# Optimization experiments

Hardware: AMD Instinct MI355X
Metric: run time of the kernel (lower is better)

Reference implementation:

```python
"""Hybrid decoder layer: parallel Griffin-style gated merge of two causal token mixers.

x (BATCH, SEQ, D_MODEL) -> pre-RMSNorm -> ONE combined input projection whose columns
are partitioned into [q | k | v | attn SiLU gate | ssm input u | ssm SiLU gate z |
merge-gate logits (2 x D_MODEL)].
  Branch A: sliding-window (128) grouped-query attention, NoPE, per-head QK RMSNorm,
            learned per-head attention sinks, banded 128-blocks; output * SiLU(gate).
  Branch B: S5-style diagonal complex SSM (groups of 16 channels sharing one 64-dim
            complex diagonal state, ZOH, per-group step), associative scan over positions,
            y = Re(C s) + D u, then GELU + GLU; output * SiLU(z).
Each branch is projected to D_MODEL, merged with per-channel sigmoid gates computed
from the normalised input, then one output projection and the residual add.
Output: (BATCH, SEQ, D_MODEL).
"""
import math
import jax, jax.numpy as jnp
from jax import lax
import numpy as np

D_MODEL = 2048
BATCH = 2
SEQ = 4096
DEPTH = 1

HEAD_DIM = 64
N_Q_HEADS = D_MODEL // 128
N_KV_HEADS = 4
Q_PER_KV = N_Q_HEADS // N_KV_HEADS
ATTN_W = N_Q_HEADS * HEAD_DIM
KV_W = N_KV_HEADS * HEAD_DIM
WINDOW = 128
BLOCK = 128
SSM_W = D_MODEL // 2
GROUP = 16
N_GROUPS = SSM_W // GROUP
STATE = 64
IN_SIZES = (ATTN_W, KV_W, KV_W, ATTN_W, SSM_W, SSM_W, D_MODEL, D_MODEL)
IN_W = sum(IN_SIZES)
NORM_EPS = 1e-6


def rms_norm(x, w):
    xf = x.astype(jnp.float32)
    y = xf * lax.rsqrt(jnp.mean(xf * xf, axis=-1, keepdims=True) + NORM_EPS)
    return (y * w.astype(jnp.float32)).astype(x.dtype)


def sliding_window_attention(q, k, v, sinks):
    b, l = q.shape[0], q.shape[1]
    nb = l // BLOCK
    qb = q.reshape(b, nb, BLOCK, N_KV_HEADS, Q_PER_KV, HEAD_DIM)
    kb = k.reshape(b, nb, BLOCK, N_KV_HEADS, HEAD_DIM)
    vb = v.reshape(b, nb, BLOCK, N_KV_HEADS, HEAD_DIM)
    k_prev = jnp.concatenate([jnp.zeros_like(kb[:, :1]), kb[:, :-1]], axis=1)
    v_prev = jnp.concatenate([jnp.zeros_like(vb[:, :1]), vb[:, :-1]], axis=1)
    kk = jnp.concatenate([k_prev, kb], axis=2)
    vv = jnp.concatenate([v_prev, vb], axis=2)
    scale = 1.0 / math.sqrt(HEAD_DIM)
    scores = jnp.einsum('bnqgrd,bnsgd->bngrqs', qb, kk).astype(jnp.float32) * scale
    q_loc = jnp.arange(BLOCK)[:, None] + BLOCK
    k_loc = jnp.arange(2 * BLOCK)[None, :]
    diff = q_loc - k_loc
    k_abs = (jnp.arange(nb)[:, None, None] - 1) * BLOCK + k_loc[None]
    valid = (diff >= 0)[None] & (diff < WINDOW)[None] & (k_abs >= 0)
    scores = jnp.where(valid[None, :, None, None], scores, -1e30)
    sink = jnp.broadcast_to(
        sinks.astype(jnp.float32).reshape(1, 1, N_KV_HEADS, Q_PER_KV, 1, 1),
        scores.shape[:-1] + (1,))
    probs = jax.nn.softmax(jnp.concatenate([scores, sink], axis=-1), axis=-1)[..., :-1]
    out = jnp.einsum('bngrqs,bnsgd->bnqgrd', probs.astype(v.dtype), vv)
    return out.reshape(b, l, ATTN_W)


def s5_ssm(u, A_re, A_im, log_dt, B_re, B_im, C_re, C_im, D_skip):
    dt = jnp.exp(log_dt)[:, None]
    mag = jnp.exp(dt * A_re)
    ab_re = mag * jnp.cos(dt * A_im)
    ab_im = mag * jnp.sin(dt * A_im)
    num_re = ab_re - 1.0
    num_im = ab_im
    den = A_re * A_re + A_im * A_im
    cf_re = (num_re * A_re + num_im * A_im) / den
    cf_im = (num_im * A_re - num_re * A_im) / den
    bu_re = jnp.einsum('blgh,gph->blgp', u, B_re)
    bu_im = jnp.einsum('blgh,gph->blgp', u, B_im)
    b_re = cf_re * bu_re - cf_im * bu_im
    b_im = cf_re * bu_im + cf_im * bu_re
    a_re = jnp.broadcast_to(ab_re, b_re.shape)
    a_im = jnp.broadcast_to(ab_im, b_im.shape)

    def combine(e1, e2):
        a1r, a1i, b1r, b1i = e1
        a2r, a2i, b2r, b2i = e2
        return (a2r * a1r - a2i * a1i,
                a2r * a1i + a2i * a1r,
                a2r * b1r - a2i * b1i + b2r,
                a2r * b1i + a2i * b1r + b2i)

    _, _, s_re, s_im = lax.associative_scan(combine, (a_re, a_im, b_re, b_im), axis=1)
    y = (jnp.einsum('blgp,ghp->blgh', s_re, C_re)
         - jnp.einsum('blgp,ghp->blgh', s_im, C_im)
         + D_skip * u)
    return y


def setup_inputs(seed: int = 0) -> dict:
    key = jax.random.key(seed)
    ks = jax.random.split(key, 20)
    f32 = jnp.float32
    n = jnp.arange(STATE, dtype=f32)
    x = jax.random.normal(ks[0], (BATCH, SEQ, D_MODEL), f32)
    norm_w = 1.0 + 0.02 * jax.random.normal(ks[1], (D_MODEL,), f32)
    w_in = jax.random.normal(ks[2], (D_MODEL, IN_W), f32) * D_MODEL ** -0.5
    q_norm_w = 1.0 + 0.02 * jax.random.normal(ks[3], (HEAD_DIM,), f32)
    k_norm_w = 1.0 + 0.02 * jax.random.normal(ks[4], (HEAD_DIM,), f32)
    sinks = jax.random.normal(ks[5], (N_Q_HEADS,), f32)
    w_attn_proj = jax.random.normal(ks[6], (ATTN_W, D_MODEL), f32) * ATTN_W ** -0.5
    A_re = -0.5 + 0.01 * jax.random.normal(ks[7], (N_GROUPS, STATE), f32)
    A_im = math.pi * n[None, :] + 0.01 * jax.random.normal(ks[8], (N_GROUPS, STATE), f32)
    log_dt = jax.random.uniform(ks[9], (N_GROUPS,), f32, math.log(1e-3), math.log(1e-1))
    b_scale = (2.0 * GROUP) ** -0.5
    B_re = jax.random.normal(ks[10], (N_GROUPS, STATE, GROUP), f32) * b_scale
    B_im = jax.random.normal(ks[11], (N_GROUPS, STATE, GROUP), f32) * b_scale
    c_scale = (2.0 * STATE) ** -0.5
    C_re = jax.random.normal(ks[12], (N_GROUPS, GROUP, STATE), f32) * c_scale
    C_im = jax.random.normal(ks[13], (N_GROUPS, GROUP, STATE), f32) * c_scale
    D_skip = jax.random.normal(ks[14], (N_GROUPS, GROUP), f32)
    w_glu = jax.random.normal(ks[15], (SSM_W, 2 * SSM_W), f32) * SSM_W ** -0.5
    b_glu = 0.01 * jax.random.normal(ks[16], (2 * SSM_W,), f32)
    w_ssm_proj = jax.random.normal(ks[17], (SSM_W, D_MODEL), f32) * SSM_W ** -0.5
    w_out = jax.random.normal(ks[18], (D_MODEL, D_MODEL), f32) * D_MODEL ** -0.5
    return {"x": x, "norm_w": norm_w, "w_in": w_in, "q_norm_w": q_norm_w,
            "k_norm_w": k_norm_w, "sinks": sinks, "w_attn_proj": w_attn_proj,
            "A_re": A_re, "A_im": A_im, "log_dt": log_dt, "B_re": B_re, "B_im": B_im,
            "C_re": C_re, "C_im": C_im, "D_skip": D_skip, "w_glu": w_glu,
            "b_glu": b_glu, "w_ssm_proj": w_ssm_proj, "w_out": w_out}


def reference(x, norm_w, w_in, q_norm_w, k_norm_w, sinks, w_attn_proj, A_re, A_im,
              log_dt, B_re, B_im, C_re, C_im, D_skip, w_glu, b_glu, w_ssm_proj, w_out):
    b, l, _ = x.shape
    split_pts = list(np.cumsum(IN_SIZES)[:-1])
    f32 = jnp.float32
    for _layer in range(DEPTH):
        h = rms_norm(x, norm_w)
        proj = h @ w_in
        q, k, v, a_gate, u, z, g_a, g_s = jnp.split(proj, split_pts, axis=-1)
        q = rms_norm(q.reshape(b, l, N_Q_HEADS, HEAD_DIM), q_norm_w)
        k = rms_norm(k.reshape(b, l, N_KV_HEADS, HEAD_DIM), k_norm_w)
        v = v.reshape(b, l, N_KV_HEADS, HEAD_DIM)
        attn = sliding_window_attention(q, k, v, sinks)
        y_a = (attn * jax.nn.silu(a_gate)) @ w_attn_proj
        u_g = u.reshape(b, l, N_GROUPS, GROUP).astype(f32)
        y_ssm = s5_ssm(u_g, A_re.astype(f32), A_im.astype(f32), log_dt.astype(f32),
                       B_re.astype(f32), B_im.astype(f32), C_re.astype(f32),
                       C_im.astype(f32), D_skip.astype(f32))
        y_ssm = jax.nn.gelu(y_ssm.reshape(b, l, SSM_W)).astype(x.dtype)
        glu_a, glu_b = jnp.split(y_ssm @ w_glu + b_glu, 2, axis=-1)
        y_s = (glu_a * jax.nn.sigmoid(glu_b) * jax.nn.silu(z)) @ w_ssm_proj
        merged = jax.nn.sigmoid(g_a) * y_a + jax.nn.sigmoid(g_s) * y_s
        x = x + merged @ w_out
    return x
```

## Files before the change

kernel.hip:

```cpp
#include <hip/hip_runtime.h>
#include <hip/hip_cooperative_groups.h>
#include <cstdio>
#include <cstdint>
namespace cg = cooperative_groups;
namespace pg8 {
#define PG8_LAS __attribute__((address_space(3)))
typedef unsigned short bf16_t;
typedef short bf16x8 __attribute__((ext_vector_type(8)));
typedef float f32x4 __attribute__((ext_vector_type(4)));
typedef unsigned u32x4 __attribute__((ext_vector_type(4)));
constexpr int BM = 256, BK = 64, HALF = 128, HTB = HALF * BK * 2  , STAGE_BYTES = 8 * HTB, NXCD = 8, WGM = 8;

__host__ __device__ __forceinline__ int lds_byte(int r, int c) { const int st = (r >> 4) * 2 + (c >> 5), rr = r & 15, cc = c & 31, ob = rr * 64 + cc * 2; return st * 1024 + (ob ^ (((ob >> 9) & 1) << 5)); }
__host__ __device__ __forceinline__ void stage_rc(int b, int& R, int& C) { const int st = b / 1024, sb = b % 1024, swz = sb ^ (((sb >> 9) & 1) << 5); R = (st >> 1) * 16 + swz / 64; C = (st & 1) * 32 + (swz % 64) / 2; }
__host__ __device__ __forceinline__ int perm32(int rho) { const int n = rho >> 4, i = rho & 15; return 8 * (i >> 2) + 4 * n + (i & 3); }

struct Unit { int pm, pn; };
struct Gemm { const bf16_t* A; const bf16_t* Bt; int M, N, K; };

struct StaticOrder {
    int nM, nN, nwg, G, c;
    __host__ __device__ void init(int M, int N, int G_, int c_) { nM = M / BM; nN = N / BM; nwg = nM * nN; G = G_; c = c_; }
    __host__ __device__ bool next(int i, Unit& u) const {
        const long L = (long)i * G + c; if (L >= nwg) return false;
        int wgid = (int)L; { const int q = nwg / NXCD, r = nwg % NXCD, xcd = wgid % NXCD, off = wgid / NXCD; wgid = (xcd < r ? xcd * (q + 1) : r * (q + 1) + (xcd - r) * q) + off; }
        const int nig = WGM * nN, gid = wgid / nig, fm = gid * WGM, gsz = (nM - fm) < WGM ? (nM - fm) : WGM;
        u.pm = fm + ((wgid % nig) % gsz); u.pn = (wgid % nig) / gsz; return true;
    }
    __device__ __forceinline__ void a_ready(const Unit&) const {}
    __device__ __forceinline__ void done(const Unit&) const {}
};

__device__ __forceinline__ unsigned cvt_pk_bf16(float lo, float hi) { unsigned r; asm volatile("v_cvt_pk_bf16_f32 %0, %1, %2" : "=v"(r) : "v"(lo), "v"(hi)); return r; }
template <class Epi, class Sched, bool ALIGN_EPI = false, bool SP2 = false>
__device__ __forceinline__ void gemm_phase(PG8_LAS unsigned char* lds, const Gemm g, const Sched& S, const Epi& E) {
    const int tid = threadIdx.x, wid = __builtin_amdgcn_readfirstlane(tid >> 6), lane = tid & 63, wr = wid >> 2, wc = wid & 3, fr = lane & 15, fq = lane >> 4;
    const int K = g.K, nt = K / BK;
    unsigned voffA[2], voffB[2];
#pragma unroll
    for (int i = 0; i < 2; ++i) { int R, C; stage_rc(tid * 16 + i * 8192, R, C); const int Rb = Epi::PERM ? ((R & ~31) + perm32(R & 31)) : R;
        voffA[i] = (unsigned)(R * K + C) * 2u; voffB[i] = (unsigned)(Rb * K + C) * 2u; }
    const size_t kstep = (size_t)(BK * 2);
    const size_t hstep = (size_t)HALF * K * 2;
    const size_t tstep = 2 * hstep;
    const unsigned ldsw = (unsigned)wid * 1024u;
    const int aoff = lds_byte(wr * 64 + fr, fq * 8), boff = lds_byte(wc * 32 + fr, fq * 8);
#define PG8_SA(b, h) (((b) * 2 + (h)) * HTB)
#define PG8_SB(b, h) ((4 + (b) * 2 + (h)) * HTB)
#define PG8_STAGE(bufoff, gbase, voff) do { _Pragma("unroll") for (int _i = 0; _i < 2; ++_i) \
        __builtin_amdgcn_global_load_lds((const unsigned*)((const char*)(gbase) + (voff)[_i]), (PG8_LAS unsigned*)(lds + (bufoff) + ldsw + _i * 8192), 16, 0, 0); } while (0)
#define PG8_LDA(dst, b, h) do { _Pragma("unroll") for (int m = 0; m < 4; ++m) _Pragma("unroll") for (int k = 0; k < 2; ++k) dst[m][k] = *(const PG8_LAS bf16x8*)(lds + PG8_SA(b, h) + aoff + m * 2048 + k * 1024); } while (0)
#define PG8_LDB(dst, b, h) do { _Pragma("unroll") for (int n = 0; n < 2; ++n) _Pragma("unroll") for (int k = 0; k < 2; ++k) dst[n][k] = *(const PG8_LAS bf16x8*)(lds + PG8_SB(b, h) + boff + n * 2048 + k * 1024); } while (0)
#define PG8_MMA(ai, bj, At, Bt) do { __builtin_amdgcn_s_setprio(1); _Pragma("unroll") for (int m = 0; m < 4; ++m) _Pragma("unroll") for (int n = 0; n < 2; ++n) _Pragma("unroll") for (int k = 0; k < 2; ++k) \
        acc[ai][bj][m][n] = __builtin_amdgcn_mfma_f32_16x16x32_bf16(Bt[n][k], At[m][k], acc[ai][bj][m][n], 0, 0, 0); __builtin_amdgcn_s_setprio(0); } while (0)
#define PG8_WAIT_V(n) asm volatile("s_waitcnt vmcnt(" #n ")" ::: "memory")
#define PG8_WAIT_L(n) asm volatile("s_waitcnt lgkmcnt(" #n ")" ::: "memory")
#define PG8_BAR __builtin_amdgcn_s_barrier()
#define PG8_SCHED __builtin_amdgcn_sched_barrier(0)
    Unit cur, nxt; int ui = 0;
    if (!S.next(0, cur)) return;
    f32x4 acc[2][2][4][2];
#pragma unroll
    for (int a = 0; a < 2; ++a)
#pragma unroll
        for (int b = 0; b < 2; ++b)
#pragma unroll
            for (int m = 0; m < 4; ++m)
#pragma unroll
                for (int n = 0; n < 2; ++n) acc[a][b][m][n] = (f32x4){0.f, 0.f, 0.f, 0.f};
    bf16x8 At[4][2], B0[2][2], B1[2][2];
    const char* cA = (const char*)g.A + (size_t)cur.pm * tstep; const char* cB = (const char*)g.Bt + (size_t)cur.pn * tstep;
    S.a_ready(cur);
    if constexpr (SP2) {
        PG8_STAGE(PG8_SB(0, 0), cB, voffB); PG8_STAGE(PG8_SB(0, 1), cB + hstep, voffB); PG8_STAGE(PG8_SA(0, 0), cA, voffA); PG8_STAGE(PG8_SA(0, 1), cA + hstep, voffA);
        if (wr == 1) PG8_BAR;
        PG8_WAIT_V(2); PG8_BAR;
        PG8_STAGE(PG8_SB(1, 0), cB + kstep, voffB); PG8_STAGE(PG8_SA(1, 0), cA + kstep, voffA); PG8_STAGE(PG8_SB(1, 1), cB + hstep + kstep, voffB);
        PG8_WAIT_V(6); PG8_BAR;
    } else {
        PG8_STAGE(PG8_SB(0, 0), cB, voffB); PG8_STAGE(PG8_SA(0, 0), cA, voffA); PG8_STAGE(PG8_SB(0, 1), cB + hstep, voffB); PG8_STAGE(PG8_SA(0, 1), cA + hstep, voffA);
        if (wr == 1) PG8_BAR;
        PG8_WAIT_V(4); PG8_BAR;
        PG8_STAGE(PG8_SB(1, 0), cB + kstep, voffB); PG8_STAGE(PG8_SA(1, 0), cA + kstep, voffA); PG8_STAGE(PG8_SB(1, 1), cB + hstep + kstep, voffB);
        PG8_WAIT_V(6); PG8_BAR;
    }
    for (;;) {
        const bool has_next = S.next(ui + 1, nxt);
        const char* nA = has_next ? (const char*)g.A + (size_t)nxt.pm * tstep : cA; const char* nB = has_next ? (const char*)g.Bt + (size_t)nxt.pn * tstep : cB;
        for (int t = 0; t < nt; t += 2) {
            const bool last = (t == nt - 2);
            const char* a1 = cA + (size_t)(t + 1) * kstep;
            const char* a2 = last ? nA : cA + (size_t)(t + 2) * kstep; const char* b2 = last ? nB : cB + (size_t)(t + 2) * kstep;
            const char* a3 = a2 + kstep; const char* b3 = b2 + kstep;
            if (last && has_next) S.a_ready(nxt);
            if constexpr (SP2) {
            PG8_LDB(B0, 0, 0); PG8_LDB(B1, 0, 1); PG8_SCHED; PG8_LDA(At, 0, 0); PG8_STAGE(PG8_SA(1, 1), a1 + hstep, voffA);
            PG8_WAIT_V(8); PG8_WAIT_L(0); PG8_BAR; PG8_MMA(0, 0, At, B0); PG8_MMA(0, 1, At, B1); PG8_BAR; PG8_SCHED;
            PG8_LDA(At, 0, 1); PG8_STAGE(PG8_SB(0, 0), b2, voffB); PG8_STAGE(PG8_SB(0, 1), b2 + hstep, voffB); PG8_STAGE(PG8_SA(0, 0), a2, voffA);
            PG8_WAIT_V(8); PG8_WAIT_L(0); PG8_BAR; PG8_MMA(1, 0, At, B0); PG8_MMA(1, 1, At, B1); PG8_BAR; PG8_SCHED;
            PG8_LDB(B0, 1, 0); PG8_LDB(B1, 1, 1); PG8_SCHED; PG8_LDA(At, 1, 0); PG8_STAGE(PG8_SA(0, 1), a2 + hstep, voffA);
            PG8_WAIT_V(8); PG8_WAIT_L(0); PG8_BAR; PG8_MMA(0, 0, At, B0); PG8_MMA(0, 1, At, B1); PG8_BAR; PG8_SCHED;
            PG8_LDA(At, 1, 1); PG8_STAGE(PG8_SB(1, 0), b3, voffB); PG8_STAGE(PG8_SB(1, 1), b3 + hstep, voffB); PG8_STAGE(PG8_SA(1, 0), a3, voffA);
            PG8_WAIT_V(8); PG8_WAIT_L(0); PG8_BAR; PG8_MMA(1, 0, At, B0); PG8_MMA(1, 1, At, B1); PG8_BAR; PG8_SCHED;
            } else {
            PG8_LDB(B0, 0, 0); PG8_SCHED; PG8_LDA(At, 0, 0); PG8_STAGE(PG8_SA(1, 1), a1 + hstep, voffA);
            PG8_WAIT_L(8); PG8_BAR; PG8_WAIT_L(0); PG8_MMA(0, 0, At, B0); PG8_BAR; PG8_SCHED;
            PG8_LDB(B1, 0, 1); PG8_STAGE(PG8_SB(0, 0), b2, voffB);
            PG8_BAR; PG8_WAIT_L(0); PG8_MMA(0, 1, At, B1); PG8_BAR;
            PG8_LDA(At, 0, 1); PG8_STAGE(PG8_SA(0, 0), a2, voffA);
            PG8_BAR; PG8_WAIT_L(0); PG8_MMA(1, 0, At, B0); PG8_BAR; PG8_SCHED;
            PG8_STAGE(PG8_SB(0, 1), b2 + hstep, voffB);
            PG8_WAIT_V(6); PG8_BAR; PG8_MMA(1, 1, At, B1); PG8_BAR;
            PG8_LDB(B0, 1, 0); PG8_SCHED; PG8_LDA(At, 1, 0); PG8_STAGE(PG8_SA(0, 1), a2 + hstep, voffA);
            PG8_WAIT_L(8); PG8_BAR; PG8_WAIT_L(0); PG8_MMA(0, 0, At, B0); PG8_BAR; PG8_SCHED;
            PG8_LDB(B1, 1, 1); PG8_STAGE(PG8_SB(1, 0), b3, voffB);
            PG8_BAR; PG8_WAIT_L(0); PG8_MMA(0, 1, At, B1); PG8_BAR;
            PG8_LDA(At, 1, 1); PG8_STAGE(PG8_SA(1, 0), a3, voffA);
            PG8_BAR; PG8_WAIT_L(0); PG8_MMA(1, 0, At, B0); PG8_BAR; PG8_SCHED;
            PG8_STAGE(PG8_SB(1, 1), b3 + hstep, voffB);
            PG8_WAIT_V(6); PG8_BAR; PG8_MMA(1, 1, At, B1); PG8_BAR;
            }
        }
        if constexpr (ALIGN_EPI) { if (wr == 0) PG8_BAR; }
        if constexpr (!Epi::AFTER_DRAIN) { E(acc, cur, wr, wc, fr, fq); S.done(cur); }
        if (!has_next) break;
#pragma unroll
        for (int a = 0; a < 2; ++a)
#pragma unroll
            for (int b = 0; b < 2; ++b)
#pragma unroll
                for (int m = 0; m < 4; ++m)
#pragma unroll
                    for (int n = 0; n < 2; ++n) acc[a][b][m][n] = (f32x4){0.f, 0.f, 0.f, 0.f};
        cur = nxt; cA = nA; cB = nB; ++ui;
        if constexpr (ALIGN_EPI) { if (wr == 1) PG8_BAR; }
    }
    PG8_WAIT_V(0);
    if constexpr (!ALIGN_EPI) { if (wr == 0) PG8_BAR; }
    PG8_BAR;
    if constexpr (Epi::AFTER_DRAIN) { E.fused(acc, cur, wr, wc, fr, fq, lds, wid, lane); S.done(cur); }
#undef PG8_SA
#undef PG8_SB
#undef PG8_STAGE
#undef PG8_LDA
#undef PG8_LDB
#undef PG8_MMA
#undef PG8_WAIT_V
#undef PG8_WAIT_L
#undef PG8_BAR
#undef PG8_SCHED
}
}

#ifndef MK_N_LAUNCHES
#define MK_N_LAUNCHES 1
#endif
constexpr int DM = 2048, SEQ = 4096, MTOK = 8192, INW = 8704;
constexpr int C_Q = 0, C_K = 1024, C_V = 1280, C_AG = 1536, C_U = 2560, C_Z = 3584, C_GA = 4608, C_GS = 6656;
constexpr float LOG2E = 1.4426950408889634f;
constexpr size_t MiB = 1u << 20;
constexpr size_t WS_WIN = 0, WS_WATTN = 34 * MiB, WS_WGLU = 38 * MiB, WS_WSSM = 42 * MiB, WS_WOUT = 46 * MiB;
constexpr size_t WS_H = 54 * MiB, WS_ATTNG = 54 * MiB, WS_YG = 70 * MiB, WS_P = 86 * MiB, WS_MG = 0, WS_BAR = 222 * MiB, WS_BAR_BYTES = 16384, WS_END = 223 * MiB;
constexpr int LDS_CTL = 131072;
constexpr size_t OUT_T = 0, OUT_E = 16 * MiB;
constexpr int LDS_BYTES = 147456;

#define LAS __attribute__((address_space(3)))
typedef unsigned short bf16_t;
typedef unsigned u32x4 __attribute__((ext_vector_type(4)));
typedef unsigned u32x2 __attribute__((ext_vector_type(2)));
typedef float f32x4 __attribute__((ext_vector_type(4)));
typedef short bf16x8 __attribute__((ext_vector_type(8)));

__device__ __forceinline__ unsigned f2bf(float f) { unsigned u = __builtin_bit_cast(unsigned, f); return (u + 0x7fffu + ((u >> 16) & 1u)) >> 16; }
__device__ __forceinline__ float bf2f(unsigned b) { return __builtin_bit_cast(float, b << 16); }
__device__ __forceinline__ float bflo(unsigned w) { return __builtin_bit_cast(float, w << 16); }
__device__ __forceinline__ float bfhi(unsigned w) { return __builtin_bit_cast(float, w & 0xffff0000u); }
__device__ __forceinline__ unsigned pk2(float lo, float hi) { return pg8::cvt_pk_bf16(lo, hi); }
__device__ __forceinline__ float fsigmoid(float x) { return __builtin_amdgcn_rcpf(1.f + __expf(-x)); }
__device__ __forceinline__ float fsilu(float x) { return x * fsigmoid(x); }
__device__ __forceinline__ float fgelu_tanh(float x) { const float z = 0.7978845608028654f * (x + 0.044715f * x * x * x); return x * fsigmoid(2.f * z); }

namespace pg8 {
struct EpiProj {
    static constexpr bool PERM = true, AFTER_DRAIN = false;
    bf16_t* O;
    __device__ __forceinline__ void operator()(const f32x4 (&acc)[2][2][4][2], const Unit& u, int wr, int wc, int fr, int fq) const {
        const int pn = u.pn;
        const int act = (pn >= 18) ? 2 : (((pn >= 6 && pn < 10) || (pn >= 14 && pn < 18)) ? 1 : 0);
        const int row0 = u.pm * BM + wr * 64 + fr, col0 = pn * BM + wc * 32 + 8 * fq;
#pragma unroll
        for (int ai = 0; ai < 2; ++ai)
#pragma unroll
            for (int m = 0; m < 4; ++m) { bf16_t* rowp = O + (size_t)(row0 + ai * HALF + m * 16) * INW + col0;
#pragma unroll
                for (int bj = 0; bj < 2; ++bj) { f32x4 v0 = acc[ai][bj][m][0], v1 = acc[ai][bj][m][1];
                    if (act == 1) {
#pragma unroll
                        for (int i = 0; i < 4; ++i) { v0[i] = fsilu(v0[i]); v1[i] = fsilu(v1[i]); } }
                    else if (act == 2) {
#pragma unroll
                        for (int i = 0; i < 4; ++i) { v0[i] = fsigmoid(v0[i]); v1[i] = fsigmoid(v1[i]); } }
                    u32x4 w; w.x = cvt_pk_bf16(v0[0], v0[1]); w.y = cvt_pk_bf16(v0[2], v0[3]); w.z = cvt_pk_bf16(v1[0], v1[1]); w.w = cvt_pk_bf16(v1[2], v1[3]);
                    *(u32x4*)(rowp + bj * HALF) = w; } }
    }
};
struct EpiYa {
    static constexpr bool PERM = true, AFTER_DRAIN = false;
    const bf16_t* P; bf16_t* Mg;
    __device__ __forceinline__ void operator()(const f32x4 (&acc)[2][2][4][2], const Unit& u, int wr, int wc, int fr, int fq) const {
        const int row0 = u.pm * BM + wr * 64 + fr, col0 = u.pn * BM + wc * 32 + 8 * fq;
#pragma unroll
        for (int ai = 0; ai < 2; ++ai)
#pragma unroll
            for (int m = 0; m < 4; ++m) { const size_t r = (size_t)(row0 + ai * HALF + m * 16);
#pragma unroll
                for (int bj = 0; bj < 2; ++bj) { const f32x4 v0 = acc[ai][bj][m][0], v1 = acc[ai][bj][m][1];
                    const u32x4 g = *(const u32x4*)(P + r * INW + C_GA + col0 + bj * HALF);
                    u32x4 w; w.x = cvt_pk_bf16(v0[0] * bflo(g.x), v0[1] * bfhi(g.x)); w.y = cvt_pk_bf16(v0[2] * bflo(g.y), v0[3] * bfhi(g.y));
                    w.z = cvt_pk_bf16(v1[0] * bflo(g.z), v1[1] * bfhi(g.z)); w.w = cvt_pk_bf16(v1[2] * bflo(g.w), v1[3] * bfhi(g.w));
                    *(u32x4*)(Mg + r * DM + col0 + bj * HALF) = w; } }
    }
};
struct EpiGlu {
    static constexpr bool PERM = true, AFTER_DRAIN = false;
    const bf16_t* P; bf16_t* T; const float* bias;
    __device__ __forceinline__ void operator()(const f32x4 (&acc)[2][2][4][2], const Unit& u, int wr, int wc, int fr, int fq) const {
        const int row0 = u.pm * BM + wr * 64 + fr, col0 = u.pn * HALF + wc * 32 + 8 * fq;
        const f32x4 ba0 = *(const f32x4*)(bias + col0), ba1 = *(const f32x4*)(bias + col0 + 4);
        const f32x4 bb0 = *(const f32x4*)(bias + 1024 + col0), bb1 = *(const f32x4*)(bias + 1024 + col0 + 4);
#pragma unroll
        for (int ai = 0; ai < 2; ++ai)
#pragma unroll
            for (int m = 0; m < 4; ++m) { const size_t r = (size_t)(row0 + ai * HALF + m * 16);
                const f32x4 a0 = acc[ai][0][m][0] + ba0, a1 = acc[ai][0][m][1] + ba1, b0 = acc[ai][1][m][0] + bb0, b1 = acc[ai][1][m][1] + bb1;
                const u32x4 z = *(const u32x4*)(P + r * INW + C_Z + col0);
                u32x4 w;
                w.x = cvt_pk_bf16(a0[0] * fsigmoid(b0[0]) * bflo(z.x), a0[1] * fsigmoid(b0[1]) * bfhi(z.x));
                w.y = cvt_pk_bf16(a0[2] * fsigmoid(b0[2]) * bflo(z.y), a0[3] * fsigmoid(b0[3]) * bfhi(z.y));
                w.z = cvt_pk_bf16(a1[0] * fsigmoid(b1[0]) * bflo(z.z), a1[1] * fsigmoid(b1[1]) * bfhi(z.z));
                w.w = cvt_pk_bf16(a1[2] * fsigmoid(b1[2]) * bflo(z.w), a1[3] * fsigmoid(b1[3]) * bfhi(z.w));
                *(u32x4*)(T + r * 1024 + col0) = w; }
    }
};
struct EpiYs {
    static constexpr bool PERM = true, AFTER_DRAIN = false;
    const bf16_t* P; bf16_t* Mg;
    __device__ __forceinline__ void operator()(const f32x4 (&acc)[2][2][4][2], const Unit& u, int wr, int wc, int fr, int fq) const {
        const int row0 = u.pm * BM + wr * 64 + fr, col0 = u.pn * BM + wc * 32 + 8 * fq;
#pragma unroll
        for (int ai = 0; ai < 2; ++ai)
#pragma unroll
            for (int m = 0; m < 4; ++m) { const size_t r = (size_t)(row0 + ai * HALF + m * 16);
#pragma unroll
                for (int bj = 0; bj < 2; ++bj) { const f32x4 v0 = acc[ai][bj][m][0], v1 = acc[ai][bj][m][1];
                    const u32x4 g = *(const u32x4*)(P + r * INW + C_GS + col0 + bj * HALF);
                    const u32x4 p = *(const u32x4*)(Mg + r * DM + col0 + bj * HALF);
                    u32x4 w; w.x = cvt_pk_bf16(bflo(p.x) + v0[0] * bflo(g.x), bfhi(p.x) + v0[1] * bfhi(g.x)); w.y = cvt_pk_bf16(bflo(p.y) + v0[2] * bflo(g.y), bfhi(p.y) + v0[3] * bfhi(g.y));
                    w.z = cvt_pk_bf16(bflo(p.z) + v1[0] * bflo(g.z), bfhi(p.z) + v1[1] * bfhi(g.z)); w.w = cvt_pk_bf16(bflo(p.w) + v1[2] * bflo(g.w), bfhi(p.w) + v1[3] * bfhi(g.w));
                    *(u32x4*)(Mg + r * DM + col0 + bj * HALF) = w; } }
    }
};
struct EpiOut {
    static constexpr bool PERM = true, AFTER_DRAIN = false;
    const float* X; float* O;
    __device__ __forceinline__ void operator()(const f32x4 (&acc)[2][2][4][2], const Unit& u, int wr, int wc, int fr, int fq) const {
        const int row0 = u.pm * BM + wr * 64 + fr, col0 = u.pn * BM + wc * 32 + 8 * fq;
#pragma unroll
        for (int ai = 0; ai < 2; ++ai)
#pragma unroll
            for (int m = 0; m < 4; ++m) { const size_t off = (size_t)(row0 + ai * HALF + m * 16) * DM + col0;
#pragma unroll
                for (int bj = 0; bj < 2; ++bj) {
                    const f32x4 x0 = *(const f32x4*)(X + off + bj * HALF), x1 = *(const f32x4*)(X + off + bj * HALF + 4);
                    *(f32x4*)(O + off + bj * HALF) = x0 + acc[ai][bj][m][0]; *(f32x4*)(O + off + bj * HALF + 4) = x1 + acc[ai][bj][m][1]; } }
    }
};
}

__device__ __forceinline__ float wave_sum(float v) {
#pragma unroll
    for (int o = 1; o < 64; o <<= 1) v += __shfl_xor(v, o);
    return v;
}
__device__ __forceinline__ void p0_transpose_item(const float* W, int K, int N, bf16_t* WT, bool glu, LAS float* scr, int item, int lane) {
    const int nblk = N / 32, kb = item / nblk, nb = item % nblk, k0 = 64 * kb, n0 = 32 * nb;
#pragma unroll 8
    for (int i = 0; i < 32; ++i) { const int kk = 2 * i + (lane >> 5); scr[kk * 33 + (lane & 31)] = W[(size_t)(k0 + kk) * N + n0 + (lane & 31)]; }
    asm volatile("s_waitcnt lgkmcnt(0)" ::: "memory");
    int d0 = n0;
    if (glu) d0 = (n0 < 1024) ? (256 * (n0 >> 7) + (n0 & 127)) : (256 * ((n0 - 1024) >> 7) + 128 + (n0 & 127));
    const int c = lane & 7;
#pragma unroll
    for (int j = 0; j < 4; ++j) { const int n = (lane >> 3) + 8 * j; const LAS float* s = scr + (8 * c) * 33 + n;
        u32x4 o; o.x = pk2(s[0 * 33], s[1 * 33]); o.y = pk2(s[2 * 33], s[3 * 33]); o.z = pk2(s[4 * 33], s[5 * 33]); o.w = pk2(s[6 * 33], s[7 * 33]);
        *(u32x4*)(WT + (size_t)(d0 + n) * K + k0 + 8 * c) = o; }
    asm volatile("s_waitcnt lgkmcnt(0)" ::: "memory");
}

struct Args { const float* in[19]; float* out; unsigned char* ws; int ph_lo, ph_hi; };

__device__ __forceinline__ void p0_prologue(const Args& a, LAS unsigned char* lds, int wave, int lane) {
    LAS float* scr = (LAS float*)(lds + wave * 16384);
    const int gw = blockIdx.x * 8 + wave, NGW = gridDim.x * 8;
    constexpr int I_IN = (DM / 64) * (INW / 32), I_A = (1024 / 64) * (2048 / 32), I_O = (2048 / 64) * (2048 / 32);
    constexpr int NITEMS = I_IN + 3 * I_A + I_O;
    unsigned char* ws = a.ws;
    for (int it = gw; it < NITEMS; it += NGW) {
        int r = it;
        if (r < I_IN) { p0_transpose_item(a.in[2], DM, INW, (bf16_t*)(ws + WS_WIN), false, scr, r, lane); continue; } r -= I_IN;
        if (r < I_A) { p0_transpose_item(a.in[6], 1024, 2048, (bf16_t*)(ws + WS_WATTN), false, scr, r, lane); continue; } r -= I_A;
        if (r < I_A) { p0_transpose_item(a.in[15], 1024, 2048, (bf16_t*)(ws + WS_WGLU), true, scr, r, lane); continue; } r -= I_A;
        if (r < I_A) { p0_transpose_item(a.in[17], 1024, 2048, (bf16_t*)(ws + WS_WSSM), false, scr, r, lane); continue; } r -= I_A;
        p0_transpose_item(a.in[18], 2048, 2048, (bf16_t*)(ws + WS_WOUT), false, scr, r, lane);
    }
    const float* x = a.in[0]; const float* nw = a.in[1]; bf16_t* H = (bf16_t*)(ws + WS_H);
    f32x4 wv[8];
#pragma unroll
    for (int j = 0; j < 8; ++j) wv[j] = *((const f32x4*)nw + lane + 64 * j);
    for (int m = gw; m < MTOK; m += NGW) {
        const f32x4* xr = (const f32x4*)(x + (size_t)m * DM) + lane;
        f32x4 v[8]; float s = 0.f;
#pragma unroll
        for (int j = 0; j < 8; ++j) { v[j] = xr[64 * j]; s += (v[j].x * v[j].x + v[j].y * v[j].y) + (v[j].z * v[j].z + v[j].w * v[j].w); }
        const float rstd = rsqrtf(wave_sum(s) * (1.f / DM) + 1e-6f);
        u32x2* o8 = (u32x2*)(H + (size_t)m * DM) + lane;
#pragma unroll
        for (int j = 0; j < 8; ++j) { u32x2 o; o.x = pk2(v[j].x * rstd * wv[j].x, v[j].y * rstd * wv[j].y); o.y = pk2(v[j].z * rstd * wv[j].z, v[j].w * rstd * wv[j].w); o8[64 * j] = o; }
    }
}

constexpr int KL_STRIDE = 144, VT_STRIDE = 528, KL_BYTES = 256 * KL_STRIDE;
__device__ __forceinline__ void attn_unit(LAS unsigned char* lds, const bf16_t* P, bf16_t* AttnG, const float* qw, const float* kw, const float* sinks, int b, int blk, int g, int tid) {
    const int lane = tid & 63, w = tid >> 6, fr = lane & 15, fq = lane >> 4;
    const long base = (long)b * SEQ + (long)blk * 128;
    LAS unsigned char* Kl = lds; LAS unsigned char* Vt = lds + KL_BYTES;
    const long tok = base + 16 * w + fr;
    u32x4 qraw[4][2]; u32x2 graw[4][4];
#pragma unroll
    for (int r = 0; r < 4; ++r) { const int h = 4 * g + r;
        qraw[r][0] = *(const u32x4*)(P + (size_t)tok * INW + C_Q + h * 64 + 8 * fq); qraw[r][1] = *(const u32x4*)(P + (size_t)tok * INW + C_Q + h * 64 + 32 + 8 * fq);
#pragma unroll
        for (int dt = 0; dt < 4; ++dt) graw[r][dt] = *(const u32x2*)(P + (size_t)tok * INW + C_AG + h * 64 + 16 * dt + 4 * fq); }
    {
        const int c = tid & 7;
        const f32x4 kw0 = *(const f32x4*)(kw + 8 * c), kw1 = *(const f32x4*)(kw + 8 * c + 4);
#pragma unroll
        for (int i = 0; i < 4; ++i) { const int key = (tid >> 3) + 64 * i; const long row = base - 128 + key;
            u32x4 raw = (u32x4){0u, 0u, 0u, 0u};
            if (blk > 0 || key >= 128) raw = *(const u32x4*)(P + (size_t)row * INW + C_K + g * 64 + 8 * c);
            float f[8] = {bflo(raw.x), bfhi(raw.x), bflo(raw.y), bfhi(raw.y), bflo(raw.z), bfhi(raw.z), bflo(raw.w), bfhi(raw.w)};
            float ss = 0.f;
#pragma unroll
            for (int e = 0; e < 8; ++e) ss += f[e] * f[e];
            ss += __shfl_xor(ss, 1); ss += __shfl_xor(ss, 2); ss += __shfl_xor(ss, 4);
            const float rstd = rsqrtf(ss * (1.f / 64.f) + 1e-6f);
            u32x4 o; o.x = pk2(f[0] * rstd * kw0[0], f[1] * rstd * kw0[1]); o.y = pk2(f[2] * rstd * kw0[2], f[3] * rstd * kw0[3]);
            o.z = pk2(f[4] * rstd * kw1[0], f[5] * rstd * kw1[1]); o.w = pk2(f[6] * rstd * kw1[2], f[7] * rstd * kw1[3]);
            *(LAS u32x4*)(Kl + key * KL_STRIDE + c * 16) = o; }
    }
    {
#pragma unroll
        for (int i = 0; i < 4; ++i) { const int key = lane + 64 * i; const long row = base - 128 + key;
            u32x4 raw = (u32x4){0u, 0u, 0u, 0u};
            if (blk > 0 || key >= 128) raw = *(const u32x4*)(P + (size_t)row * INW + C_V + g * 64 + 8 * w);
            LAS unsigned short* vp = (LAS unsigned short*)(Vt + (8 * w) * VT_STRIDE + key * 2);
            vp[0 * (VT_STRIDE / 2)] = (unsigned short)(raw.x & 0xffffu); vp[1 * (VT_STRIDE / 2)] = (unsigned short)(raw.x >> 16);
            vp[2 * (VT_STRIDE / 2)] = (unsigned short)(raw.y & 0xffffu); vp[3 * (VT_STRIDE / 2)] = (unsigned short)(raw.y >> 16);
            vp[4 * (VT_STRIDE / 2)] = (unsigned short)(raw.z & 0xffffu); vp[5 * (VT_STRIDE / 2)] = (unsigned short)(raw.z >> 16);
            vp[6 * (VT_STRIDE / 2)] = (unsigned short)(raw.w & 0xffffu); vp[7 * (VT_STRIDE / 2)] = (unsigned short)(raw.w >> 16); }
    }
    __syncthreads();
    const f32x4 qwa0 = *(const f32x4*)(qw + 8 * fq), qwa1 = *(const f32x4*)(qw + 8 * fq + 4), qwb0 = *(const f32x4*)(qw + 32 + 8 * fq), qwb1 = *(const f32x4*)(qw + 32 + 8 * fq + 4);
#pragma unroll
    for (int r = 0; r < 4; ++r) {
        const int h = 4 * g + r;
        const u32x4 r0 = qraw[r][0], r1 = qraw[r][1];
        float q0[8] = {bflo(r0.x), bfhi(r0.x), bflo(r0.y), bfhi(r0.y), bflo(r0.z), bfhi(r0.z), bflo(r0.w), bfhi(r0.w)};
        float q1[8] = {bflo(r1.x), bfhi(r1.x), bflo(r1.y), bfhi(r1.y), bflo(r1.z), bfhi(r1.z), bflo(r1.w), bfhi(r1.w)};
        float ss = 0.f;
#pragma unroll
        for (int e = 0; e < 8; ++e) ss += q0[e] * q0[e] + q1[e] * q1[e];
        ss += __shfl_xor(ss, 16); ss += __shfl_xor(ss, 32);
        const float qs = rsqrtf(ss * (1.f / 64.f) + 1e-6f) * (0.125f * LOG2E);
        u32x4 qa, qb;
        qa.x = pk2(q0[0] * qs * qwa0[0], q0[1] * qs * qwa0[1]); qa.y = pk2(q0[2] * qs * qwa0[2], q0[3] * qs * qwa0[3]); qa.z = pk2(q0[4] * qs * qwa1[0], q0[5] * qs * qwa1[1]); qa.w = pk2(q0[6] * qs * qwa1[2], q0[7] * qs * qwa1[3]);
        qb.x = pk2(q1[0] * qs * qwb0[0], q1[1] * qs * qwb0[1]); qb.y = pk2(q1[2] * qs * qwb0[2], q1[3] * qs * qwb0[3]); qb.z = pk2(q1[4] * qs * qwb1[0], q1[5] * qs * qwb1[1]); qb.w = pk2(q1[6] * qs * qwb1[2], q1[7] * qs * qwb1[3]);
        const bf16x8 qf0 = __builtin_bit_cast(bf16x8, qa), qf1 = __builtin_bit_cast(bf16x8, qb);
        f32x4 s[9];
#pragma unroll
        for (int tt = 0; tt < 9; ++tt) { const LAS unsigned char* kp = Kl + (16 * (w + tt) + fr) * KL_STRIDE + 16 * fq;
            const bf16x8 a0 = *(const LAS bf16x8*)kp, a1 = *(const LAS bf16x8*)(kp + 64);
            f32x4 z = (f32x4){0.f, 0.f, 0.f, 0.f};
            z = __builtin_amdgcn_mfma_f32_16x16x32_bf16(a0, qf0, z, 0, 0, 0); s[tt] = __builtin_amdgcn_mfma_f32_16x16x32_bf16(a1, qf1, z, 0, 0, 0); }
        const float sink2 = sinks[h] * LOG2E; float mx = sink2;
#pragma unroll
        for (int tt = 0; tt < 9; ++tt)
#pragma unroll
            for (int j = 0; j < 4; ++j) { const int diff = 128 + fr - 16 * tt - 4 * fq - j; const bool ok = (diff >= 0) && (diff < 128) && (blk > 0 || (w + tt) >= 8);
                s[tt][j] = ok ? s[tt][j] : -INFINITY; mx = fmaxf(mx, s[tt][j]); }
        mx = fmaxf(mx, __shfl_xor(mx, 16)); mx = fmaxf(mx, __shfl_xor(mx, 32));
        float l = 0.f;
#pragma unroll
        for (int tt = 0; tt < 9; ++tt)
#pragma unroll
            for (int j = 0; j < 4; ++j) { s[tt][j] = __builtin_amdgcn_exp2f(s[tt][j] - mx); l += s[tt][j]; }
        l += __shfl_xor(l, 16); l += __shfl_xor(l, 32); l += __builtin_amdgcn_exp2f(sink2 - mx);
        const float inv = 1.f / l;
        f32x4 o[4];
#pragma unroll
        for (int dt = 0; dt < 4; ++dt) o[dt] = (f32x4){0.f, 0.f, 0.f, 0.f};
#pragma unroll
        for (int cc = 0; cc < 5; ++cc) { const int T1 = w + 2 * cc; const int T2c = (T1 + 1 > 15) ? 15 : (T1 + 1);
            u32x4 pw; pw.x = pk2(s[2 * cc][0], s[2 * cc][1]); pw.y = pk2(s[2 * cc][2], s[2 * cc][3]);
            if (cc < 4) { pw.z = pk2(s[2 * cc + 1 > 8 ? 8 : 2 * cc + 1][0], s[2 * cc + 1 > 8 ? 8 : 2 * cc + 1][1]); pw.w = pk2(s[2 * cc + 1 > 8 ? 8 : 2 * cc + 1][2], s[2 * cc + 1 > 8 ? 8 : 2 * cc + 1][3]); } else { pw.z = 0u; pw.w = 0u; }
            const bf16x8 pf = __builtin_bit_cast(bf16x8, pw);
#pragma unroll
            for (int dt = 0; dt < 4; ++dt) { const LAS unsigned char* vp = Vt + (16 * dt + fr) * VT_STRIDE;
                const u32x2 lo = *(const LAS u32x2*)(vp + (16 * T1 + 4 * fq) * 2), hi = *(const LAS u32x2*)(vp + (16 * T2c + 4 * fq) * 2);
                u32x4 av; av.x = lo.x; av.y = lo.y; av.z = hi.x; av.w = hi.y;
                o[dt] = __builtin_amdgcn_mfma_f32_16x16x32_bf16(__builtin_bit_cast(bf16x8, av), pf, o[dt], 0, 0, 0); } }
#pragma unroll
        for (int dt = 0; dt < 4; ++dt) { const int col = h * 64 + 16 * dt + 4 * fq;
            const u32x2 gt = graw[r][dt];
            u32x2 ov; ov.x = pk2(o[dt][0] * inv * bflo(gt.x), o[dt][1] * inv * bfhi(gt.x)); ov.y = pk2(o[dt][2] * inv * bflo(gt.y), o[dt][3] * inv * bfhi(gt.y));
            *(u32x2*)(AttnG + (size_t)tok * 1024 + col) = ov; }
    }
    __syncthreads();
}

constexpr int SW_RS = 132, SW_BYTES = 16 * SW_RS * 4;
constexpr int SSM_CH = 256, SSM_NCH = SEQ / SSM_CH, SSM_NST = SSM_CH / 16, SSM_ITEMS = 2 * 64 * SSM_NCH;
typedef float f32x2 __attribute__((ext_vector_type(2)));
template <bool PASSB>
__device__ __forceinline__ void ssm_item(LAS unsigned char* wl, const Args& a, const bf16_t* P, float* E, bf16_t* Yg, int b, int g, int c, int lane) {
    const int fr = lane & 15, fq = lane >> 4;
    const float* A_re = a.in[7]; const float* A_im = a.in[8]; const float* log_dt = a.in[9]; const float* B_re = a.in[10]; const float* B_im = a.in[11];
    const float* C_re = a.in[12]; const float* C_im = a.in[13]; const float* D_skip = a.in[14];
    const float dt = expf(log_dt[g]);
    float abr, abi;
    { const float ar = A_re[g * 64 + lane], ai = A_im[g * 64 + lane]; const float mag = expf(dt * ar); float sn, cs; sincosf(dt * ai, &sn, &cs); abr = mag * cs; abi = mag * sn; }
    bf16x8 bq[8];
#pragma unroll
    for (int nt = 0; nt < 8; ++nt) { const int p = 8 * nt + (fr >> 1);
        const float ar = A_re[g * 64 + p], ai = A_im[g * 64 + p]; const float mag = expf(dt * ar); float sn, cs; sincosf(dt * ai, &sn, &cs);
        const float nr = mag * cs - 1.0f, ni = mag * sn, den = ar * ar + ai * ai; const float cfr = (nr * ar + ni * ai) / den, cfi = (ni * ar - nr * ai) / den;
        const float* br = B_re + ((size_t)(g * 64 + p)) * 16 + 8 * (fq & 1); const float* bi = B_im + ((size_t)(g * 64 + p)) * 16 + 8 * (fq & 1);
        const f32x4 br0 = *(const f32x4*)br, br1 = *(const f32x4*)(br + 4), bi0 = *(const f32x4*)bi, bi1 = *(const f32x4*)(bi + 4);
        const float m0 = (fr & 1) ? cfi : cfr, m1 = (fr & 1) ? cfr : -cfi;
        float v[8];
#pragma unroll
        for (int i = 0; i < 4; ++i) { v[i] = m0 * br0[i] + m1 * bi0[i]; v[4 + i] = m0 * br1[i] + m1 * bi1[i]; }
        if (fq >= 2) {
#pragma unroll
            for (int i = 0; i < 8; ++i) v[i] = v[i] - bf2f(f2bf(v[i])); }
        u32x4 w_; w_.x = pk2(v[0], v[1]); w_.y = pk2(v[2], v[3]); w_.z = pk2(v[4], v[5]); w_.w = pk2(v[6], v[7]);
        bq[nt] = __builtin_bit_cast(bf16x8, w_); }
    bf16x8 cch[4], ccl[4]; float dsk[4];
    if (PASSB) {
#pragma unroll
        for (int ks = 0; ks < 4; ++ks) { const size_t co = ((size_t)(g * 16 + fr)) * 64 + 16 * ks + 4 * fq;
            const f32x4 cr = *(const f32x4*)(C_re + co), ci = *(const f32x4*)(C_im + co);
            float v[8] = {cr[0], -ci[0], cr[1], -ci[1], cr[2], -ci[2], cr[3], -ci[3]}; float lo[8];
#pragma unroll
            for (int i = 0; i < 8; ++i) lo[i] = v[i] - bf2f(f2bf(v[i]));
            u32x4 wh, wl_; wh.x = pk2(v[0], v[1]); wh.y = pk2(v[2], v[3]); wh.z = pk2(v[4], v[5]); wh.w = pk2(v[6], v[7]);
            wl_.x = pk2(lo[0], lo[1]); wl_.y = pk2(lo[2], lo[3]); wl_.z = pk2(lo[4], lo[5]); wl_.w = pk2(lo[6], lo[7]);
            cch[ks] = __builtin_bit_cast(bf16x8, wh); ccl[ks] = __builtin_bit_cast(bf16x8, wl_); }
#pragma unroll
        for (int j = 0; j < 4; ++j) dsk[j] = D_skip[g * 16 + 4 * fq + j];
    }
    const long tok0 = (long)b * SEQ + (long)c * SSM_CH;
    const bf16_t* up = P + (size_t)(tok0 + fr) * INW + C_U + 16 * g;
    float sr = 0.f, si = 0.f;
    if (PASSB) {
        const float* Eb = E + ((size_t)(b * 64 + g) * SSM_NCH) * 128;
        float pr = abr, pi = abi;
#pragma unroll
        for (int i = 0; i < 8; ++i) { const float nr = pr * pr - pi * pi, ni = 2.f * pr * pi; pr = nr; pi = ni; }
        for (int cp = 0; cp < c; ++cp) { const float er = Eb[(size_t)cp * 128 + lane], ei = Eb[(size_t)cp * 128 + 64 + lane];
            const float nr = fmaf(pr, sr, fmaf(-pi, si, er)), ni = fmaf(pr, si, fmaf(pi, sr, ei)); sr = nr; si = ni; }
    }
    LAS float* W = (LAS float*)wl; LAS unsigned* Wu = (LAS unsigned*)wl;
    u32x4 ucur = *(const u32x4*)(up + 8 * (fq & 1));
    u32x2 uucur = (u32x2){0u, 0u};
    if (PASSB) uucur = *(const u32x2*)(up + 4 * fq);
#pragma unroll 1
    for (int st = 0; st < SSM_NST; ++st) {
        const int stn = (st + 1 < SSM_NST) ? st + 1 : st;
        const u32x4 unext = *(const u32x4*)(up + (size_t)stn * 16 * INW + 8 * (fq & 1));
        u32x2 uunext = (u32x2){0u, 0u};
        if (PASSB) uunext = *(const u32x2*)(up + (size_t)stn * 16 * INW + 4 * fq);
        const bf16x8 uf = __builtin_bit_cast(bf16x8, ucur);
#pragma unroll
        for (int nt = 0; nt < 8; ++nt) { f32x4 z = (f32x4){0.f, 0.f, 0.f, 0.f};
            z = __builtin_amdgcn_mfma_f32_16x16x32_bf16(bq[nt], uf, z, 0, 0, 0);
            *(LAS f32x4*)(W + fr * SW_RS + 16 * nt + 4 * fq) = z; }
        asm volatile("s_waitcnt lgkmcnt(0)" ::: "memory");
        f32x2 bb[16];
#pragma unroll
        for (int t = 0; t < 16; ++t) bb[t] = *(const LAS f32x2*)(W + t * SW_RS + 2 * lane);
        asm volatile("s_waitcnt lgkmcnt(0)" ::: "memory");
#pragma unroll
        for (int t = 0; t < 16; ++t) {
            const float nr = fmaf(abr, sr, fmaf(-abi, si, bb[t].x)), ni = fmaf(abr, si, fmaf(abi, sr, bb[t].y)); sr = nr; si = ni;
            if (PASSB) { const unsigned hh = pk2(sr, si); const unsigned ll = pk2(sr - bflo(hh), si - bfhi(hh)); Wu[t * SW_RS + lane] = hh; Wu[t * SW_RS + 64 + lane] = ll; } }
        if (PASSB) {
            asm volatile("s_waitcnt lgkmcnt(0)" ::: "memory");
            f32x4 y = (f32x4){0.f, 0.f, 0.f, 0.f};
#pragma unroll
            for (int ks = 0; ks < 4; ++ks) { const bf16x8 fh = *(const LAS bf16x8*)(Wu + fr * SW_RS + 16 * ks + 4 * fq), fl = *(const LAS bf16x8*)(Wu + fr * SW_RS + 64 + 16 * ks + 4 * fq);
                y = __builtin_amdgcn_mfma_f32_16x16x32_bf16(cch[ks], fh, y, 0, 0, 0);
                y = __builtin_amdgcn_mfma_f32_16x16x32_bf16(cch[ks], fl, y, 0, 0, 0);
                y = __builtin_amdgcn_mfma_f32_16x16x32_bf16(ccl[ks], fh, y, 0, 0, 0); }
            const float y0 = fgelu_tanh(y[0] + dsk[0] * bflo(uucur.x)), y1 = fgelu_tanh(y[1] + dsk[1] * bfhi(uucur.x)), y2 = fgelu_tanh(y[2] + dsk[2] * bflo(uucur.y)), y3 = fgelu_tanh(y[3] + dsk[3] * bfhi(uucur.y));
            u32x2 ov; ov.x = pk2(y0, y1); ov.y = pk2(y2, y3);
            *(u32x2*)(Yg + (size_t)(tok0 + 16 * st + fr) * 1024 + 16 * g + 4 * fq) = ov;
            asm volatile("s_waitcnt lgkmcnt(0)" ::: "memory");
        }
        ucur = unext; uucur = uunext;
    }
    if (!PASSB) { float* Eo = E + ((size_t)((b * 64 + g) * SSM_NCH + c)) * 128; Eo[lane] = sr; Eo[64 + lane] = si; }
}

#define XB_TMO      128
#define XB_XCNT(j)  (256  + 64 * (j))
#define XB_XSUB(j)  (1280 + 64 * (j))
#define XB_XGEN(j)  (2304 + 64 * (j))
#define XB_TOP      3328
#define XB_TOPGEN   3392
#define XCD_BAR_WORDS 3456
#define XB_SPIN_CAP (1u << 18)

__device__ __forceinline__ unsigned xb_ld(unsigned* p)              { return __hip_atomic_load(p, __ATOMIC_RELAXED, __HIP_MEMORY_SCOPE_AGENT); }
__device__ __forceinline__ unsigned xb_add(unsigned* p, unsigned v) { return __hip_atomic_fetch_add(p, v, __ATOMIC_RELAXED, __HIP_MEMORY_SCOPE_AGENT); }
__device__ __forceinline__ unsigned xb_xcc_id() { return (unsigned)__builtin_amdgcn_s_getreg((3 << 11) | 20) & 0xFu; }
#define XB_SPIN(cond, bar) do { unsigned _sp = 0; while (cond) { __builtin_amdgcn_s_sleep(1); \
    if ((++_sp & 255u) == 0u) { if (xb_ld(&(bar)[XB_TMO])) break; if (_sp > XB_SPIN_CAP) { atomicAdd(&(bar)[XB_TMO], 1u); break; } } } } while (0)

struct XcdBarrier {
    unsigned* bar; unsigned x;
    volatile LAS unsigned* st;
};

__device__ __forceinline__ XcdBarrier xcd_barrier_post(unsigned* bar, volatile LAS unsigned* st) {
    XcdBarrier b; b.bar = bar; b.x = xb_xcc_id(); b.st = st;
    if (threadIdx.x == 0) (void)xb_add(&bar[XB_XCNT(b.x)], 1u);
    return b;
}
__device__ __forceinline__ void xcd_barrier_complete(unsigned* bar, unsigned x, unsigned& nloc, unsigned& nx) {
    const unsigned G = gridDim.x * gridDim.y * gridDim.z;
    unsigned sum, cnt, mine, sp = 0u;
    for (;;) {
        sum = 0u; cnt = 0u; mine = 0u;
#pragma unroll
        for (unsigned j = 0; j < 16; ++j) { const unsigned c = xb_ld(&bar[XB_XCNT(j)]); sum += c; cnt += (c > 0u) ? 1u : 0u; mine = (j == x) ? c : mine; }
        if (sum == G) break;
        __builtin_amdgcn_s_sleep(1);
        if ((++sp & 255u) == 0u) { if (xb_ld(&bar[XB_TMO])) break; if (sp > XB_SPIN_CAP) { atomicAdd(&bar[XB_TMO], 1u); break; } }
    }
    nloc = mine > 0u ? mine : 1u; nx = cnt > 0u ? cnt : 1u;
}

__device__ __forceinline__ void xcd_barrier(const XcdBarrier& b) {
    asm volatile("s_waitcnt vmcnt(0)" ::: "memory");
    __syncthreads();
    if (threadIdx.x == 0) {
        unsigned* bar = b.bar;
        __builtin_amdgcn_s_waitcnt(0);
        unsigned nloc = b.st[0], nx = b.st[1];
        if (nloc == 0u) { xcd_barrier_complete(bar, b.x, nloc, nx); b.st[0] = nloc; b.st[1] = nx; }
        const unsigned old = xb_add(&bar[XB_XSUB(b.x)], 1u);
        const unsigned gen = old / nloc;
        if (old + 1u == (gen + 1u) * nloc) {
            __builtin_amdgcn_fence(__ATOMIC_RELEASE, "agent");
            asm volatile("s_waitcnt vmcnt(0)" ::: "memory");
            const unsigned og = xb_add(&bar[XB_TOP], 1u);
            const unsigned tg = og / nx;
            if (og + 1u == (tg + 1u) * nx) xb_add(&bar[XB_TOPGEN], 1u);
            else XB_SPIN(xb_ld(&bar[XB_TOPGEN]) == tg, bar);
            __builtin_amdgcn_fence(__ATOMIC_ACQUIRE, "agent");
            xb_add(&bar[XB_XGEN(b.x)], 1u);
            asm volatile("s_waitcnt vmcnt(0)" ::: "memory");
        } else {
            XB_SPIN(xb_ld(&bar[XB_XGEN(b.x)]) == gen, bar);
            __builtin_amdgcn_fence(__ATOMIC_ACQUIRE, "agent");
            asm volatile("s_waitcnt vmcnt(0)" ::: "memory");
        }
    }
    __syncthreads();
}

__global__ void __launch_bounds__(512, 2) fwd(Args a) {
    extern __shared__ __attribute__((aligned(16))) unsigned char lds_raw[];
    LAS unsigned char* lds = (LAS unsigned char*)lds_raw;
    cg::grid_group grid = cg::this_grid();
    const int tid = threadIdx.x, lane = tid & 63, wave = __builtin_amdgcn_readfirstlane(tid >> 6);
    const int G = gridDim.x, bx = blockIdx.x;
    unsigned char* ws = a.ws;
    bf16_t* WinT = (bf16_t*)(ws + WS_WIN); bf16_t* WattnT = (bf16_t*)(ws + WS_WATTN); bf16_t* WgluT = (bf16_t*)(ws + WS_WGLU); bf16_t* WssmT = (bf16_t*)(ws + WS_WSSM); bf16_t* WoutT = (bf16_t*)(ws + WS_WOUT);
    bf16_t* H = (bf16_t*)(ws + WS_H); bf16_t* AttnG = (bf16_t*)(ws + WS_ATTNG); bf16_t* Yg = (bf16_t*)(ws + WS_YG); bf16_t* P = (bf16_t*)(ws + WS_P); bf16_t* Mg = (bf16_t*)(ws + WS_MG);
    bf16_t* T = (bf16_t*)((unsigned char*)a.out + OUT_T); float* E = (float*)((unsigned char*)a.out + OUT_E);
    const int lo = a.ph_lo, hi = a.ph_hi;
#define IN(k) (lo <= (k) && (k) < hi)
    if (tid < 16) ((LAS unsigned*)(lds + LDS_CTL))[tid] = 0u;
    __syncthreads();
    XcdBarrier bar = xcd_barrier_post((unsigned*)(ws + WS_BAR), (volatile LAS unsigned*)(lds + LDS_CTL) + 8);
    if (hi == 99) grid.sync();
#define SEAM(k) do { if (IN(k) && IN((k) + 1)) xcd_barrier(bar); } while (0)

    if (IN(0)) { p0_prologue(a, lds, wave, lane); __syncthreads(); }
    SEAM(0);
    if (IN(1)) { pg8::Gemm g{H, WinT, MTOK, INW, DM}; pg8::StaticOrder S; S.init(MTOK, INW, G, bx); pg8::EpiProj Ep{P};
        pg8::gemm_phase<pg8::EpiProj, pg8::StaticOrder, true, true>(lds, g, S, Ep); }
    SEAM(1);
    if (IN(2)) {
        for (int u = bx; u < 256; u += G) { const int g = u & 3, blk = (u >> 2) & 31, b = u >> 7; attn_unit(lds, P, AttnG, a.in[3], a.in[4], a.in[5], b, blk, g, tid); }
        const int gw = bx * 8 + wave, NGW = G * 8;
        for (int it = gw; it < SSM_ITEMS; it += NGW) { const int c = it & (SSM_NCH - 1), g = (it / SSM_NCH) & 63, b = it / (SSM_NCH * 64); ssm_item<false>(lds + wave * SW_BYTES, a, P, E, Yg, b, g, c, lane); }
        __syncthreads();
    }
    SEAM(2);
    if (IN(3)) {
        const int gw = bx * 8 + wave, NGW = G * 8;
        for (int it = gw; it < SSM_ITEMS; it += NGW) { const int c = it & (SSM_NCH - 1), g = (it / SSM_NCH) & 63, b = it / (SSM_NCH * 64); ssm_item<true>(lds + wave * SW_BYTES, a, P, E, Yg, b, g, c, lane); }
        __syncthreads();
        pg8::Gemm g{AttnG, WattnT, MTOK, DM, 1024}; pg8::StaticOrder S; S.init(MTOK, DM, G, bx); pg8::EpiYa Ep{P, Mg};
        pg8::gemm_phase<pg8::EpiYa, pg8::StaticOrder, true, true>(lds, g, S, Ep);
    }
    SEAM(3);
    if (IN(4)) { pg8::Gemm g{Yg, WgluT, MTOK, DM, 1024}; pg8::StaticOrder S; S.init(MTOK, DM, G, bx); pg8::EpiGlu Ep{P, T, a.in[16]};
        pg8::gemm_phase<pg8::EpiGlu, pg8::StaticOrder, true, true>(lds, g, S, Ep); }
    SEAM(4);
    if (IN(5)) { pg8::Gemm g{T, WssmT, MTOK, DM, 1024}; pg8::StaticOrder S; S.init(MTOK, DM, G, bx); pg8::EpiYs Ep{P, Mg};
        pg8::gemm_phase<pg8::EpiYs, pg8::StaticOrder, true, true>(lds, g, S, Ep); }
    SEAM(5);
    if (IN(6)) { pg8::Gemm g{Mg, WoutT, MTOK, DM, DM}; pg8::StaticOrder S; S.init(MTOK, DM, G, bx); pg8::EpiOut Ep{a.in[0], a.out};
        pg8::gemm_phase<pg8::EpiOut, pg8::StaticOrder, true, true>(lds, g, S, Ep); }
#undef IN
#undef SEAM
}

extern "C" void kernel_launch(void* const* d_in, const int* in_sizes, int n_in, void* d_out, int out_size, void* d_ws, size_t ws_size, hipStream_t stream) {
    static int grid = 0;
    if (grid == 0) {
        if (n_in != 19 || out_size != MTOK * DM || ws_size < WS_END) { fprintf(stderr, "kernel_launch: unexpected shapes (n_in %d out %d ws %zu)\n", n_in, out_size, ws_size); grid = -1; return; }
        int dev = 0, cus = 0, per_cu = 0;
        (void)hipGetDevice(&dev); (void)hipDeviceGetAttribute(&cus, hipDeviceAttributeMultiprocessorCount, dev);
        (void)hipFuncSetAttribute((const void*)fwd, hipFuncAttributeMaxDynamicSharedMemorySize, LDS_BYTES);
        (void)hipOccupancyMaxActiveBlocksPerMultiprocessor(&per_cu, (const void*)fwd, 512, LDS_BYTES);
        if (per_cu < 1) per_cu = 1;
        grid = cus * per_cu;
        (void)hipGetLastError();
    }
    if (grid < 0) return;
    if (MK_N_LAUNCHES == 1) (void)hipMemsetAsync((unsigned char*)d_ws + WS_BAR, 0, WS_BAR_BYTES, stream);
    Args a{};
    for (int i = 0; i < 19; ++i) a.in[i] = (const float*)d_in[i];
    a.out = (float*)d_out; a.ws = (unsigned char*)d_ws;
#if MK_N_LAUNCHES == 1
    a.ph_lo = 0; a.ph_hi = 7;
    void* args[] = {&a};
    hipError_t e = hipLaunchCooperativeKernel((const void*)fwd, dim3(grid), dim3(512), args, LDS_BYTES, stream);
    if (e != hipSuccess) fprintf(stderr, "cooperative launch failed: %s (grid %d)\n", hipGetErrorString(e), grid);
#else
    for (int ph = 0; ph < 7; ++ph) { a.ph_lo = ph; a.ph_hi = ph + 1; hipLaunchKernelGGL(fwd, dim3(grid), dim3(512), LDS_BYTES, stream, a); }
#endif
}
```

Baseline: 626.6 us.

## Fuse projection with attention/SSM work queue and merge attn/ssm output GEMMs

Replaces the grid barrier between the input projection and the mixer phase with a counter-based early barrier and a dynamic work queue that distributes attention and SSM chunks. The SSM input is written by the projection epilogue in a group-contiguous layout. The attention output projection and the SSM output projection are merged into one dual GEMM that accumulates both into the same registers, with gate scaling by ratio. Epilogues now prefetch gate values, and the residual epilogue uses nontemporal loads and stores. These changes aim to remove grid-sync idle time and extra Mg round trips. In exchange they add spin-waits and a gate-ratio trick that can lose precision when the gate is near zero.

New measurement: 540.8 us. -13.7%, faster.

```diff
diff --git a/kernel.hip b/kernel.hip
--- a/kernel.hip
+++ b/kernel.hip
@@ -15,8 +15,8 @@
 __host__ __device__ __forceinline__ void stage_rc(int b, int& R, int& C) { const int st = b / 1024, sb = b % 1024, swz = sb ^ (((sb >> 9) & 1) << 5); R = (st >> 1) * 16 + swz / 64; C = (st & 1) * 32 + (swz % 64) / 2; }
 __host__ __device__ __forceinline__ int perm32(int rho) { const int n = rho >> 4, i = rho & 15; return 8 * (i >> 2) + 4 * n + (i & 3); }
 
-struct Unit { int pm, pn; };
-struct Gemm { const bf16_t* A; const bf16_t* Bt; int M, N, K; };
+struct Unit { int pm, pn, w; };
+struct Gemm { const bf16_t* A; const bf16_t* Bt; int M, N, K; const bf16_t* A2; const bf16_t* Bt2; };
 
 struct StaticOrder {
     int nM, nN, nwg, G, c;
@@ -25,7 +25,7 @@
         const long L = (long)i * G + c; if (L >= nwg) return false;
         int wgid = (int)L; { const int q = nwg / NXCD, r = nwg % NXCD, xcd = wgid % NXCD, off = wgid / NXCD; wgid = (xcd < r ? xcd * (q + 1) : r * (q + 1) + (xcd - r) * q) + off; }
         const int nig = WGM * nN, gid = wgid / nig, fm = gid * WGM, gsz = (nM - fm) < WGM ? (nM - fm) : WGM;
-        u.pm = fm + ((wgid % nig) % gsz); u.pn = (wgid % nig) / gsz; return true;
+        u.pm = fm + ((wgid % nig) % gsz); u.pn = (wgid % nig) / gsz; u.w = 0; return true;
     }
     __device__ __forceinline__ void a_ready(const Unit&) const {}
     __device__ __forceinline__ void done(const Unit&) const {}
@@ -69,7 +69,7 @@
 #pragma unroll
                 for (int n = 0; n < 2; ++n) acc[a][b][m][n] = (f32x4){0.f, 0.f, 0.f, 0.f};
     bf16x8 At[4][2], B0[2][2], B1[2][2];
-    const char* cA = (const char*)g.A + (size_t)cur.pm * tstep; const char* cB = (const char*)g.Bt + (size_t)cur.pn * tstep;
+    const char* cA = (const char*)((Epi::DUAL && cur.w) ? g.A2 : g.A) + (size_t)cur.pm * tstep; const char* cB = (const char*)((Epi::DUAL && cur.w) ? g.Bt2 : g.Bt) + (size_t)cur.pn * tstep;
     S.a_ready(cur);
     if constexpr (SP2) {
         PG8_STAGE(PG8_SB(0, 0), cB, voffB); PG8_STAGE(PG8_SB(0, 1), cB + hstep, voffB); PG8_STAGE(PG8_SA(0, 0), cA, voffA); PG8_STAGE(PG8_SA(0, 1), cA + hstep, voffA);
@@ -86,7 +86,7 @@
     }
     for (;;) {
         const bool has_next = S.next(ui + 1, nxt);
-        const char* nA = has_next ? (const char*)g.A + (size_t)nxt.pm * tstep : cA; const char* nB = has_next ? (const char*)g.Bt + (size_t)nxt.pn * tstep : cB;
+        const char* nA = has_next ? (const char*)((Epi::DUAL && nxt.w) ? g.A2 : g.A) + (size_t)nxt.pm * tstep : cA; const char* nB = has_next ? (const char*)((Epi::DUAL && nxt.w) ? g.Bt2 : g.Bt) + (size_t)nxt.pn * tstep : cB;
         for (int t = 0; t < nt; t += 2) {
             const bool last = (t == nt - 2);
             const char* a1 = cA + (size_t)(t + 1) * kstep;
@@ -124,6 +124,7 @@
         if constexpr (ALIGN_EPI) { if (wr == 0) PG8_BAR; }
         if constexpr (!Epi::AFTER_DRAIN) { E(acc, cur, wr, wc, fr, fq); S.done(cur); }
         if (!has_next) break;
+        if (!Epi::DUAL || cur.w)
 #pragma unroll
         for (int a = 0; a < 2; ++a)
 #pragma unroll
@@ -160,9 +161,9 @@
 constexpr float LOG2E = 1.4426950408889634f;
 constexpr size_t MiB = 1u << 20;
 constexpr size_t WS_WIN = 0, WS_WATTN = 34 * MiB, WS_WGLU = 38 * MiB, WS_WSSM = 42 * MiB, WS_WOUT = 46 * MiB;
-constexpr size_t WS_H = 54 * MiB, WS_ATTNG = 54 * MiB, WS_YG = 70 * MiB, WS_P = 86 * MiB, WS_MG = 0, WS_BAR = 222 * MiB, WS_BAR_BYTES = 16384, WS_END = 223 * MiB;
-constexpr int LDS_CTL = 131072;
-constexpr size_t OUT_T = 0, OUT_E = 16 * MiB;
+constexpr size_t WS_H = 54 * MiB, WS_ATTNG = 224 * MiB  , WS_YG = 70 * MiB, WS_P = 86 * MiB, WS_MG = 0, WS_BAR = 222 * MiB, WS_BAR_BYTES = 16384, WS_TBQ = 222 * MiB + 65536, WS_TCC = WS_TBQ + 524288, WS_TAB = WS_TCC + 524288, WS_END = 240 * MiB;
+constexpr int LDS_CTL = 147200;
+constexpr size_t OUT_T = 0, OUT_E = 16 * MiB, OUT_U2 = 32 * MiB;
 constexpr int LDS_BYTES = 147456;
 
 #define LAS __attribute__((address_space(3)))
@@ -171,22 +172,37 @@
 typedef unsigned u32x2 __attribute__((ext_vector_type(2)));
 typedef float f32x4 __attribute__((ext_vector_type(4)));
 typedef short bf16x8 __attribute__((ext_vector_type(8)));
+typedef float f32x2 __attribute__((ext_vector_type(2)));
 
 __device__ __forceinline__ unsigned f2bf(float f) { unsigned u = __builtin_bit_cast(unsigned, f); return (u + 0x7fffu + ((u >> 16) & 1u)) >> 16; }
 __device__ __forceinline__ float bf2f(unsigned b) { return __builtin_bit_cast(float, b << 16); }
 __device__ __forceinline__ float bflo(unsigned w) { return __builtin_bit_cast(float, w << 16); }
 __device__ __forceinline__ float bfhi(unsigned w) { return __builtin_bit_cast(float, w & 0xffff0000u); }
 __device__ __forceinline__ unsigned pk2(float lo, float hi) { return pg8::cvt_pk_bf16(lo, hi); }
+typedef __bf16 bf16x2_t __attribute__((ext_vector_type(2)));
+__device__ __forceinline__ unsigned pk2c(float lo, float hi) { const f32x2 v = {lo, hi}; const bf16x2_t b = __builtin_convertvector(v, bf16x2_t); return __builtin_bit_cast(unsigned, b); }
 __device__ __forceinline__ float fsigmoid(float x) { return __builtin_amdgcn_rcpf(1.f + __expf(-x)); }
 __device__ __forceinline__ float fsilu(float x) { return x * fsigmoid(x); }
 __device__ __forceinline__ float fgelu_tanh(float x) { const float z = 0.7978845608028654f * (x + 0.044715f * x * x * x); return x * fsigmoid(2.f * z); }
 
 namespace pg8 {
 struct EpiProj {
-    static constexpr bool PERM = true, AFTER_DRAIN = false;
-    bf16_t* O;
+    static constexpr bool PERM = true, AFTER_DRAIN = false, DUAL = false;
+    bf16_t* O; bf16_t* U2;
     __device__ __forceinline__ void operator()(const f32x4 (&acc)[2][2][4][2], const Unit& u, int wr, int wc, int fr, int fq) const {
         const int pn = u.pn;
+        if (pn >= 10 && pn < 14) {
+            const int row0 = u.pm * BM + wr * 64 + fr, cu0 = (pn - 10) * BM + wc * 32 + 8 * fq;
+#pragma unroll
+            for (int ai = 0; ai < 2; ++ai)
+#pragma unroll
+                for (int m = 0; m < 4; ++m) { const int row = row0 + ai * HALF + m * 16; const int bb = row >> 12, t = row & 4095;
+#pragma unroll
+                    for (int bj = 0; bj < 2; ++bj) { const f32x4 v0 = acc[ai][bj][m][0], v1 = acc[ai][bj][m][1]; const int cu = cu0 + bj * HALF;
+                        u32x4 w; w.x = cvt_pk_bf16(v0[0], v0[1]); w.y = cvt_pk_bf16(v0[2], v0[3]); w.z = cvt_pk_bf16(v1[0], v1[1]); w.w = cvt_pk_bf16(v1[2], v1[3]);
+                        *(u32x4*)(U2 + ((size_t)(bb * 64 + (cu >> 4)) * 4096 + t) * 16 + (cu & 15)) = w; } }
+            return;
+        }
         const int act = (pn >= 18) ? 2 : (((pn >= 6 && pn < 10) || (pn >= 14 && pn < 18)) ? 1 : 0);
         const int row0 = u.pm * BM + wr * 64 + fr, col0 = pn * BM + wc * 32 + 8 * fq;
 #pragma unroll
@@ -206,27 +222,38 @@
     }
 };
 struct EpiYa {
-    static constexpr bool PERM = true, AFTER_DRAIN = false;
-    const bf16_t* P; bf16_t* Mg;
+    static constexpr bool PERM = true, AFTER_DRAIN = false, DUAL = false;
+    const bf16_t* __restrict__ P; bf16_t* __restrict__ Mg;
     __device__ __forceinline__ void operator()(const f32x4 (&acc)[2][2][4][2], const Unit& u, int wr, int wc, int fr, int fq) const {
         const int row0 = u.pm * BM + wr * 64 + fr, col0 = u.pn * BM + wc * 32 + 8 * fq;
+        u32x4 g[2][4][2];
 #pragma unroll
         for (int ai = 0; ai < 2; ++ai)
 #pragma unroll
+            for (int m = 0; m < 4; ++m)
+#pragma unroll
+                for (int bj = 0; bj < 2; ++bj) g[ai][m][bj] = *(const u32x4*)(P + (size_t)(row0 + ai * HALF + m * 16) * INW + C_GA + col0 + bj * HALF);
+#pragma unroll
+        for (int ai = 0; ai < 2; ++ai)
+#pragma unroll
             for (int m = 0; m < 4; ++m) { const size_t r = (size_t)(row0 + ai * HALF + m * 16);
 #pragma unroll
-                for (int bj = 0; bj < 2; ++bj) { const f32x4 v0 = acc[ai][bj][m][0], v1 = acc[ai][bj][m][1];
-                    const u32x4 g = *(const u32x4*)(P + r * INW + C_GA + col0 + bj * HALF);
-                    u32x4 w; w.x = cvt_pk_bf16(v0[0] * bflo(g.x), v0[1] * bfhi(g.x)); w.y = cvt_pk_bf16(v0[2] * bflo(g.y), v0[3] * bfhi(g.y));
-                    w.z = cvt_pk_bf16(v1[0] * bflo(g.z), v1[1] * bfhi(g.z)); w.w = cvt_pk_bf16(v1[2] * bflo(g.w), v1[3] * bfhi(g.w));
+                for (int bj = 0; bj < 2; ++bj) { const f32x4 v0 = acc[ai][bj][m][0], v1 = acc[ai][bj][m][1]; const u32x4 gg = g[ai][m][bj];
+                    u32x4 w; w.x = cvt_pk_bf16(v0[0] * bflo(gg.x), v0[1] * bfhi(gg.x)); w.y = cvt_pk_bf16(v0[2] * bflo(gg.y), v0[3] * bfhi(gg.y));
+                    w.z = cvt_pk_bf16(v1[0] * bflo(gg.z), v1[1] * bfhi(gg.z)); w.w = cvt_pk_bf16(v1[2] * bflo(gg.w), v1[3] * bfhi(gg.w));
                     *(u32x4*)(Mg + r * DM + col0 + bj * HALF) = w; } }
     }
 };
 struct EpiGlu {
-    static constexpr bool PERM = true, AFTER_DRAIN = false;
-    const bf16_t* P; bf16_t* T; const float* bias;
+    static constexpr bool PERM = true, AFTER_DRAIN = false, DUAL = false;
+    const bf16_t* __restrict__ P; bf16_t* __restrict__ T; const float* __restrict__ bias;
     __device__ __forceinline__ void operator()(const f32x4 (&acc)[2][2][4][2], const Unit& u, int wr, int wc, int fr, int fq) const {
         const int row0 = u.pm * BM + wr * 64 + fr, col0 = u.pn * HALF + wc * 32 + 8 * fq;
+        u32x4 zz[2][4];
+#pragma unroll
+        for (int ai = 0; ai < 2; ++ai)
+#pragma unroll
+            for (int m = 0; m < 4; ++m) zz[ai][m] = *(const u32x4*)(P + (size_t)(row0 + ai * HALF + m * 16) * INW + C_Z + col0);
         const f32x4 ba0 = *(const f32x4*)(bias + col0), ba1 = *(const f32x4*)(bias + col0 + 4);
         const f32x4 bb0 = *(const f32x4*)(bias + 1024 + col0), bb1 = *(const f32x4*)(bias + 1024 + col0 + 4);
 #pragma unroll
@@ -234,7 +261,7 @@
 #pragma unroll
             for (int m = 0; m < 4; ++m) { const size_t r = (size_t)(row0 + ai * HALF + m * 16);
                 const f32x4 a0 = acc[ai][0][m][0] + ba0, a1 = acc[ai][0][m][1] + ba1, b0 = acc[ai][1][m][0] + bb0, b1 = acc[ai][1][m][1] + bb1;
-                const u32x4 z = *(const u32x4*)(P + r * INW + C_Z + col0);
+                const u32x4 z = zz[ai][m];
                 u32x4 w;
                 w.x = cvt_pk_bf16(a0[0] * fsigmoid(b0[0]) * bflo(z.x), a0[1] * fsigmoid(b0[1]) * bfhi(z.x));
                 w.y = cvt_pk_bf16(a0[2] * fsigmoid(b0[2]) * bflo(z.y), a0[3] * fsigmoid(b0[3]) * bfhi(z.y));
@@ -244,36 +271,91 @@
     }
 };
 struct EpiYs {
-    static constexpr bool PERM = true, AFTER_DRAIN = false;
-    const bf16_t* P; bf16_t* Mg;
+    static constexpr bool PERM = true, AFTER_DRAIN = false, DUAL = false;
+    const bf16_t* __restrict__ P; bf16_t* Mg;
     __device__ __forceinline__ void operator()(const f32x4 (&acc)[2][2][4][2], const Unit& u, int wr, int wc, int fr, int fq) const {
         const int row0 = u.pm * BM + wr * 64 + fr, col0 = u.pn * BM + wc * 32 + 8 * fq;
 #pragma unroll
-        for (int ai = 0; ai < 2; ++ai)
+        for (int ai = 0; ai < 2; ++ai) {
+            u32x4 g[4][2], p[4][2];
+#pragma unroll
+            for (int m = 0; m < 4; ++m)
+#pragma unroll
+                for (int bj = 0; bj < 2; ++bj) { const size_t r = (size_t)(row0 + ai * HALF + m * 16);
+                    g[m][bj] = *(const u32x4*)(P + r * INW + C_GS + col0 + bj * HALF); p[m][bj] = *(const u32x4*)(Mg + r * DM + col0 + bj * HALF); }
+            asm volatile("" ::: "memory");
 #pragma unroll
             for (int m = 0; m < 4; ++m) { const size_t r = (size_t)(row0 + ai * HALF + m * 16);
 #pragma unroll
-                for (int bj = 0; bj < 2; ++bj) { const f32x4 v0 = acc[ai][bj][m][0], v1 = acc[ai][bj][m][1];
-                    const u32x4 g = *(const u32x4*)(P + r * INW + C_GS + col0 + bj * HALF);
-                    const u32x4 p = *(const u32x4*)(Mg + r * DM + col0 + bj * HALF);
-                    u32x4 w; w.x = cvt_pk_bf16(bflo(p.x) + v0[0] * bflo(g.x), bfhi(p.x) + v0[1] * bfhi(g.x)); w.y = cvt_pk_bf16(bflo(p.y) + v0[2] * bflo(g.y), bfhi(p.y) + v0[3] * bfhi(g.y));
-                    w.z = cvt_pk_bf16(bflo(p.z) + v1[0] * bflo(g.z), bfhi(p.z) + v1[1] * bfhi(g.z)); w.w = cvt_pk_bf16(bflo(p.w) + v1[2] * bflo(g.w), bfhi(p.w) + v1[3] * bfhi(g.w));
+                for (int bj = 0; bj < 2; ++bj) { const f32x4 v0 = acc[ai][bj][m][0], v1 = acc[ai][bj][m][1]; const u32x4 gg = g[m][bj], pp = p[m][bj];
+                    u32x4 w; w.x = cvt_pk_bf16(bflo(pp.x) + v0[0] * bflo(gg.x), bfhi(pp.x) + v0[1] * bfhi(gg.x)); w.y = cvt_pk_bf16(bflo(pp.y) + v0[2] * bflo(gg.y), bfhi(pp.y) + v0[3] * bfhi(gg.y));
+                    w.z = cvt_pk_bf16(bflo(pp.z) + v1[0] * bflo(gg.z), bfhi(pp.z) + v1[1] * bfhi(gg.z)); w.w = cvt_pk_bf16(bflo(pp.w) + v1[2] * bflo(gg.w), bfhi(pp.w) + v1[3] * bfhi(gg.w));
                     *(u32x4*)(Mg + r * DM + col0 + bj * HALF) = w; } }
+            asm volatile("" ::: "memory");
+        }
+    }
+};
+struct EpiDual {
+    static constexpr bool PERM = true, AFTER_DRAIN = false, DUAL = true;
+    const bf16_t* __restrict__ P; bf16_t* __restrict__ Mg;
+    __device__ __forceinline__ void operator()(f32x4 (&acc)[2][2][4][2], const Unit& u, int wr, int wc, int fr, int fq) const {
+        const int row0 = u.pm * BM + wr * 64 + fr, col0 = u.pn * BM + wc * 32 + 8 * fq;
+        if (u.w == 0) {
+#pragma unroll
+            for (int ai = 0; ai < 2; ++ai) {
+                u32x4 ga[4][2], gs[4][2];
+#pragma unroll
+                for (int m = 0; m < 4; ++m)
+#pragma unroll
+                    for (int bj = 0; bj < 2; ++bj) { const size_t r = (size_t)(row0 + ai * HALF + m * 16);
+                        ga[m][bj] = *(const u32x4*)(P + r * INW + C_GA + col0 + bj * HALF); gs[m][bj] = *(const u32x4*)(P + r * INW + C_GS + col0 + bj * HALF); }
+#pragma unroll
+                for (int m = 0; m < 4; ++m)
+#pragma unroll
+                    for (int bj = 0; bj < 2; ++bj) { const u32x4 a_ = ga[m][bj], s_ = gs[m][bj]; f32x4& v0 = acc[ai][bj][m][0]; f32x4& v1 = acc[ai][bj][m][1];
+                        v0[0] *= bflo(a_.x) * __builtin_amdgcn_rcpf(1e-30f + bflo(s_.x)); v0[1] *= bfhi(a_.x) * __builtin_amdgcn_rcpf(1e-30f + bfhi(s_.x)); v0[2] *= bflo(a_.y) * __builtin_amdgcn_rcpf(1e-30f + bflo(s_.y)); v0[3] *= bfhi(a_.y) * __builtin_amdgcn_rcpf(1e-30f + bfhi(s_.y));
+                        v1[0] *= bflo(a_.z) * __builtin_amdgcn_rcpf(1e-30f + bflo(s_.z)); v1[1] *= bfhi(a_.z) * __builtin_amdgcn_rcpf(1e-30f + bfhi(s_.z)); v1[2] *= bflo(a_.w) * __builtin_amdgcn_rcpf(1e-30f + bflo(s_.w)); v1[3] *= bfhi(a_.w) * __builtin_amdgcn_rcpf(1e-30f + bfhi(s_.w)); }
+            }
+        } else {
+#pragma unroll
+            for (int ai = 0; ai < 2; ++ai) {
+                u32x4 gs[4][2];
+#pragma unroll
+                for (int m = 0; m < 4; ++m)
+#pragma unroll
+                    for (int bj = 0; bj < 2; ++bj) gs[m][bj] = *(const u32x4*)(P + (size_t)(row0 + ai * HALF + m * 16) * INW + C_GS + col0 + bj * HALF);
+#pragma unroll
+                for (int m = 0; m < 4; ++m) { const size_t r = (size_t)(row0 + ai * HALF + m * 16);
+#pragma unroll
+                    for (int bj = 0; bj < 2; ++bj) { const f32x4 v0 = acc[ai][bj][m][0], v1 = acc[ai][bj][m][1]; const u32x4 gg = gs[m][bj];
+                        u32x4 w; w.x = cvt_pk_bf16(v0[0] * bflo(gg.x), v0[1] * bfhi(gg.x)); w.y = cvt_pk_bf16(v0[2] * bflo(gg.y), v0[3] * bfhi(gg.y));
+                        w.z = cvt_pk_bf16(v1[0] * bflo(gg.z), v1[1] * bfhi(gg.z)); w.w = cvt_pk_bf16(v1[2] * bflo(gg.w), v1[3] * bfhi(gg.w));
+                        *(u32x4*)(Mg + r * DM + col0 + bj * HALF) = w; } }
+            }
+        }
     }
 };
 struct EpiOut {
-    static constexpr bool PERM = true, AFTER_DRAIN = false;
-    const float* X; float* O;
+    static constexpr bool PERM = true, AFTER_DRAIN = false, DUAL = false;
+    const float* __restrict__ X; float* __restrict__ O;
     __device__ __forceinline__ void operator()(const f32x4 (&acc)[2][2][4][2], const Unit& u, int wr, int wc, int fr, int fq) const {
         const int row0 = u.pm * BM + wr * 64 + fr, col0 = u.pn * BM + wc * 32 + 8 * fq;
 #pragma unroll
-        for (int ai = 0; ai < 2; ++ai)
-#pragma unroll
-            for (int m = 0; m < 4; ++m) { const size_t off = (size_t)(row0 + ai * HALF + m * 16) * DM + col0;
-#pragma unroll
-                for (int bj = 0; bj < 2; ++bj) {
-                    const f32x4 x0 = *(const f32x4*)(X + off + bj * HALF), x1 = *(const f32x4*)(X + off + bj * HALF + 4);
-                    *(f32x4*)(O + off + bj * HALF) = x0 + acc[ai][bj][m][0]; *(f32x4*)(O + off + bj * HALF + 4) = x1 + acc[ai][bj][m][1]; } }
+        for (int ai = 0; ai < 2; ++ai) {
+            f32x4 xv[4][2][2];
+#pragma unroll
+            for (int m = 0; m < 4; ++m)
+#pragma unroll
+                for (int bj = 0; bj < 2; ++bj) { const size_t off = (size_t)(row0 + ai * HALF + m * 16) * DM + col0 + bj * HALF;
+                    xv[m][bj][0] = __builtin_nontemporal_load((const f32x4*)(X + off)); xv[m][bj][1] = __builtin_nontemporal_load((const f32x4*)(X + off + 4)); }
+            asm volatile("" ::: "memory");
+#pragma unroll
+            for (int m = 0; m < 4; ++m)
+#pragma unroll
+                for (int bj = 0; bj < 2; ++bj) { const size_t off = (size_t)(row0 + ai * HALF + m * 16) * DM + col0 + bj * HALF;
+                    __builtin_nontemporal_store(xv[m][bj][0] + acc[ai][bj][m][0], (f32x4*)(O + off)); __builtin_nontemporal_store(xv[m][bj][1] + acc[ai][bj][m][1], (f32x4*)(O + off + 4)); }
+            asm volatile("" ::: "memory");
+        }
     }
 };
 }
@@ -283,50 +365,122 @@
     for (int o = 1; o < 64; o <<= 1) v += __shfl_xor(v, o);
     return v;
 }
-__device__ __forceinline__ void p0_transpose_item(const float* W, int K, int N, bf16_t* WT, bool glu, LAS float* scr, int item, int lane) {
-    const int nblk = N / 32, kb = item / nblk, nb = item % nblk, k0 = 64 * kb, n0 = 32 * nb;
-#pragma unroll 8
-    for (int i = 0; i < 32; ++i) { const int kk = 2 * i + (lane >> 5); scr[kk * 33 + (lane & 31)] = W[(size_t)(k0 + kk) * N + n0 + (lane & 31)]; }
+struct Args { const float* in[19]; float* out; unsigned char* ws; int ph_lo, ph_hi; };
+constexpr int P0_I_IN = (DM / 64) * (INW / 32), P0_I_A = (1024 / 64) * (2048 / 32), P0_I_O = (2048 / 64) * (2048 / 32);
+constexpr int P0_NITEMS = P0_I_IN + 3 * P0_I_A + P0_I_O;
+struct P0Item { const float* W; bf16_t* WT; int K, N, k0, n0, d0; };
+__device__ __forceinline__ P0Item p0_item(const Args& a, int it) {
+    P0Item r; int glu = 0; unsigned char* ws = a.ws;
+    if (it < P0_I_IN) { r.W = a.in[2]; r.K = DM; r.N = INW; r.WT = (bf16_t*)(ws + WS_WIN); }
+    else { it -= P0_I_IN;
+        if (it < P0_I_A) { r.W = a.in[6]; r.K = 1024; r.N = 2048; r.WT = (bf16_t*)(ws + WS_WATTN); }
+        else { it -= P0_I_A;
+            if (it < P0_I_A) { r.W = a.in[15]; r.K = 1024; r.N = 2048; r.WT = (bf16_t*)(ws + WS_WGLU); glu = 1; }
+            else { it -= P0_I_A;
+                if (it < P0_I_A) { r.W = a.in[17]; r.K = 1024; r.N = 2048; r.WT = (bf16_t*)(ws + WS_WSSM); }
+                else { it -= P0_I_A; r.W = a.in[18]; r.K = 2048; r.N = 2048; r.WT = (bf16_t*)(ws + WS_WOUT); } } } }
+    const int nblk = r.N / 32, kb = it / nblk, nb = it % nblk; r.k0 = 64 * kb; r.n0 = 32 * nb;
+    r.d0 = glu ? ((r.n0 < 1024) ? (256 * (r.n0 >> 7) + (r.n0 & 127)) : (256 * ((r.n0 - 1024) >> 7) + 128 + (r.n0 & 127))) : r.n0;
+    return r;
+}
+__device__ __forceinline__ void p0_load(const P0Item& t, f32x4 (&v)[8], int lane) {
+#pragma unroll
+    for (int i = 0; i < 8; ++i) v[i] = __builtin_nontemporal_load((const f32x4*)(t.W + (size_t)(t.k0 + (lane >> 3) + 8 * i) * t.N + t.n0 + 4 * (lane & 7)));
+}
+__device__ __forceinline__ void p0_store(const P0Item& t, const f32x4 (&v)[8], LAS float* scr, int lane) {
+#pragma unroll
+    for (int i = 0; i < 8; ++i) { LAS float* d = scr + ((lane >> 3) + 8 * i) * 33 + 4 * (lane & 7); d[0] = v[i].x; d[1] = v[i].y; d[2] = v[i].z; d[3] = v[i].w; }
     asm volatile("s_waitcnt lgkmcnt(0)" ::: "memory");
-    int d0 = n0;
-    if (glu) d0 = (n0 < 1024) ? (256 * (n0 >> 7) + (n0 & 127)) : (256 * ((n0 - 1024) >> 7) + 128 + (n0 & 127));
     const int c = lane & 7;
 #pragma unroll
     for (int j = 0; j < 4; ++j) { const int n = (lane >> 3) + 8 * j; const LAS float* s = scr + (8 * c) * 33 + n;
         u32x4 o; o.x = pk2(s[0 * 33], s[1 * 33]); o.y = pk2(s[2 * 33], s[3 * 33]); o.z = pk2(s[4 * 33], s[5 * 33]); o.w = pk2(s[6 * 33], s[7 * 33]);
-        *(u32x4*)(WT + (size_t)(d0 + n) * K + k0 + 8 * c) = o; }
+        *(u32x4*)(t.WT + (size_t)(t.d0 + n) * t.K + t.k0 + 8 * c) = o; }
     asm volatile("s_waitcnt lgkmcnt(0)" ::: "memory");
 }
-
-struct Args { const float* in[19]; float* out; unsigned char* ws; int ph_lo, ph_hi; };
-
+__device__ __forceinline__ void p0_weights(const Args& a, LAS float* scr, int it_lo, int it_hi, int gw, int nw, int lane) {
+    int it = it_lo + gw; if (it >= it_hi) return;
+    P0Item cur = p0_item(a, it); f32x4 v[8]; p0_load(cur, v, lane);
+    for (;;) {
+        const int itn = it + nw; const bool more = itn < it_hi;
+        P0Item nxt = cur; f32x4 vn[8];
+        if (more) { nxt = p0_item(a, itn); p0_load(nxt, vn, lane); }
+        p0_store(cur, v, scr, lane);
+        if (!more) break;
+        cur = nxt; it = itn;
+#pragma unroll
+        for (int i = 0; i < 8; ++i) v[i] = vn[i];
+    }
+}
+__device__ __forceinline__ void ssm_table_task(const Args& a, int task, int lane) {
+    const int fr = lane & 15, fq = lane >> 4;
+    const float* A_re = a.in[7]; const float* A_im = a.in[8]; const float* log_dt = a.in[9]; const float* B_re = a.in[10]; const float* B_im = a.in[11];
+    const float* C_re = a.in[12]; const float* C_im = a.in[13];
+    const int g = task / 13, sub = task % 13;
+    if (sub < 8) {
+        const int nt = sub; const int p = 8 * nt + (fr >> 1);
+        const float dt = expf(log_dt[g]);
+        const float ar = A_re[g * 64 + p], ai = A_im[g * 64 + p];
+        const float* br = B_re + ((size_t)(g * 64 + p)) * 16 + 8 * (fq & 1); const float* bi = B_im + ((size_t)(g * 64 + p)) * 16 + 8 * (fq & 1);
+        const f32x4 br0 = *(const f32x4*)br, br1 = *(const f32x4*)(br + 4), bi0 = *(const f32x4*)bi, bi1 = *(const f32x4*)(bi + 4);
+        const float mag = expf(dt * ar); float sn, cs; sincosf(dt * ai, &sn, &cs);
+        const float nr = mag * cs - 1.0f, ni = mag * sn, den = ar * ar + ai * ai; const float cfr = (nr * ar + ni * ai) / den, cfi = (ni * ar - nr * ai) / den;
+        const float m0 = (fr & 1) ? cfi : cfr, m1 = (fr & 1) ? cfr : -cfi;
+        float v[8];
+#pragma unroll
+        for (int i = 0; i < 4; ++i) { v[i] = m0 * br0[i] + m1 * bi0[i]; v[4 + i] = m0 * br1[i] + m1 * bi1[i]; }
+        if (fq >= 2) {
+#pragma unroll
+            for (int i = 0; i < 8; ++i) v[i] = v[i] - bf2f(f2bf(v[i])); }
+        u32x4 w_; w_.x = pk2(v[0], v[1]); w_.y = pk2(v[2], v[3]); w_.z = pk2(v[4], v[5]); w_.w = pk2(v[6], v[7]);
+        ((u32x4*)(a.ws + WS_TBQ))[(g * 8 + nt) * 64 + lane] = w_;
+    } else if (sub < 12) {
+        const int ks = sub - 8; const size_t co = ((size_t)(g * 16 + fr)) * 64 + 16 * ks + 4 * fq;
+        const f32x4 cr = *(const f32x4*)(C_re + co), ci = *(const f32x4*)(C_im + co);
+        float v[8] = {cr[0], -ci[0], cr[1], -ci[1], cr[2], -ci[2], cr[3], -ci[3]}; float lo[8];
+#pragma unroll
+        for (int i = 0; i < 8; ++i) lo[i] = v[i] - bf2f(f2bf(v[i]));
+        u32x4 wh, wl_; wh.x = pk2(v[0], v[1]); wh.y = pk2(v[2], v[3]); wh.z = pk2(v[4], v[5]); wh.w = pk2(v[6], v[7]);
+        wl_.x = pk2(lo[0], lo[1]); wl_.y = pk2(lo[2], lo[3]); wl_.z = pk2(lo[4], lo[5]); wl_.w = pk2(lo[6], lo[7]);
+        ((u32x4*)(a.ws + WS_TCC))[((g * 4 + ks) * 2 + 0) * 64 + lane] = wh; ((u32x4*)(a.ws + WS_TCC))[((g * 4 + ks) * 2 + 1) * 64 + lane] = wl_;
+    } else {
+        const float dt = expf(log_dt[g]);
+        const float ar = A_re[g * 64 + lane], ai = A_im[g * 64 + lane]; const float mag = expf(dt * ar); float sn, cs; sincosf(dt * ai, &sn, &cs);
+        ((f32x2*)(a.ws + WS_TAB))[g * 64 + lane] = (f32x2){mag * cs, mag * sn};
+    }
+}
 __device__ __forceinline__ void p0_prologue(const Args& a, LAS unsigned char* lds, int wave, int lane) {
     LAS float* scr = (LAS float*)(lds + wave * 16384);
     const int gw = blockIdx.x * 8 + wave, NGW = gridDim.x * 8;
-    constexpr int I_IN = (DM / 64) * (INW / 32), I_A = (1024 / 64) * (2048 / 32), I_O = (2048 / 64) * (2048 / 32);
-    constexpr int NITEMS = I_IN + 3 * I_A + I_O;
     unsigned char* ws = a.ws;
-    for (int it = gw; it < NITEMS; it += NGW) {
-        int r = it;
-        if (r < I_IN) { p0_transpose_item(a.in[2], DM, INW, (bf16_t*)(ws + WS_WIN), false, scr, r, lane); continue; } r -= I_IN;
-        if (r < I_A) { p0_transpose_item(a.in[6], 1024, 2048, (bf16_t*)(ws + WS_WATTN), false, scr, r, lane); continue; } r -= I_A;
-        if (r < I_A) { p0_transpose_item(a.in[15], 1024, 2048, (bf16_t*)(ws + WS_WGLU), true, scr, r, lane); continue; } r -= I_A;
-        if (r < I_A) { p0_transpose_item(a.in[17], 1024, 2048, (bf16_t*)(ws + WS_WSSM), false, scr, r, lane); continue; } r -= I_A;
-        p0_transpose_item(a.in[18], 2048, 2048, (bf16_t*)(ws + WS_WOUT), false, scr, r, lane);
-    }
     const float* x = a.in[0]; const float* nw = a.in[1]; bf16_t* H = (bf16_t*)(ws + WS_H);
     f32x4 wv[8];
 #pragma unroll
     for (int j = 0; j < 8; ++j) wv[j] = *((const f32x4*)nw + lane + 64 * j);
-    for (int m = gw; m < MTOK; m += NGW) {
-        const f32x4* xr = (const f32x4*)(x + (size_t)m * DM) + lane;
-        f32x4 v[8]; float s = 0.f;
-#pragma unroll
-        for (int j = 0; j < 8; ++j) { v[j] = xr[64 * j]; s += (v[j].x * v[j].x + v[j].y * v[j].y) + (v[j].z * v[j].z + v[j].w * v[j].w); }
+    int m = gw;
+    f32x4 v[8];
+    if (m < MTOK) {
+#pragma unroll
+        for (int j = 0; j < 8; ++j) v[j] = __builtin_nontemporal_load((const f32x4*)(x + (size_t)m * DM) + lane + 64 * j); }
+    for (int t = gw; t < 64 * 13; t += NGW) ssm_table_task(a, t, lane);
+    p0_weights(a, scr, 0, P0_I_IN, gw, NGW, lane);
+    if (m >= MTOK) return;
+    for (;;) {
+        const int mn = m + NGW; const bool more = mn < MTOK; f32x4 vn[8];
+        if (more) {
+#pragma unroll
+            for (int j = 0; j < 8; ++j) vn[j] = __builtin_nontemporal_load((const f32x4*)(x + (size_t)mn * DM) + lane + 64 * j); }
+        float s = 0.f;
+#pragma unroll
+        for (int j = 0; j < 8; ++j) s += (v[j].x * v[j].x + v[j].y * v[j].y) + (v[j].z * v[j].z + v[j].w * v[j].w);
         const float rstd = rsqrtf(wave_sum(s) * (1.f / DM) + 1e-6f);
         u32x2* o8 = (u32x2*)(H + (size_t)m * DM) + lane;
 #pragma unroll
         for (int j = 0; j < 8; ++j) { u32x2 o; o.x = pk2(v[j].x * rstd * wv[j].x, v[j].y * rstd * wv[j].y); o.y = pk2(v[j].z * rstd * wv[j].z, v[j].w * rstd * wv[j].w); o8[64 * j] = o; }
+        if (!more) break;
+        m = mn;
+#pragma unroll
+        for (int j = 0; j < 8; ++j) v[j] = vn[j];
     }
 }
 
@@ -336,19 +490,29 @@
     const long base = (long)b * SEQ + (long)blk * 128;
     LAS unsigned char* Kl = lds; LAS unsigned char* Vt = lds + KL_BYTES;
     const long tok = base + 16 * w + fr;
-    u32x4 qraw[4][2]; u32x2 graw[4][4];
+    u32x4 qraw[4][2]; u32x2 graw[4][4]; u32x4 kraw[4], vraw[4];
+    const int c = tid & 7;
+#pragma unroll
+    for (int i = 0; i < 4; ++i) { int key = (tid >> 3) + 64 * i; if (blk == 0 && key < 128) key += 128;
+        kraw[i] = *(const u32x4*)(P + (size_t)(base - 128 + key) * INW + C_K + g * 64 + 8 * c); }
+#pragma unroll
+    for (int i = 0; i < 4; ++i) { int key = lane + 64 * i; if (blk == 0 && key < 128) key += 128;
+        vraw[i] = *(const u32x4*)(P + (size_t)(base - 128 + key) * INW + C_V + g * 64 + 8 * w); }
 #pragma unroll
     for (int r = 0; r < 4; ++r) { const int h = 4 * g + r;
         qraw[r][0] = *(const u32x4*)(P + (size_t)tok * INW + C_Q + h * 64 + 8 * fq); qraw[r][1] = *(const u32x4*)(P + (size_t)tok * INW + C_Q + h * 64 + 32 + 8 * fq);
 #pragma unroll
         for (int dt = 0; dt < 4; ++dt) graw[r][dt] = *(const u32x2*)(P + (size_t)tok * INW + C_AG + h * 64 + 16 * dt + 4 * fq); }
+    const f32x4 kw0 = *(const f32x4*)(kw + 8 * c), kw1 = *(const f32x4*)(kw + 8 * c + 4);
+    const f32x4 qwa0 = *(const f32x4*)(qw + 8 * fq), qwa1 = *(const f32x4*)(qw + 8 * fq + 4), qwb0 = *(const f32x4*)(qw + 32 + 8 * fq), qwb1 = *(const f32x4*)(qw + 32 + 8 * fq + 4);
+    const f32x4 sk4 = *(const f32x4*)(sinks + 4 * g);
+    if (blk == 0) {
+#pragma unroll
+        for (int i = 0; i < 2; ++i) { kraw[i] = (u32x4){0u, 0u, 0u, 0u}; vraw[i] = (u32x4){0u, 0u, 0u, 0u}; } }
     {
-        const int c = tid & 7;
         const f32x4 kw0 = *(const f32x4*)(kw + 8 * c), kw1 = *(const f32x4*)(kw + 8 * c + 4);
 #pragma unroll
-        for (int i = 0; i < 4; ++i) { const int key = (tid >> 3) + 64 * i; const long row = base - 128 + key;
-            u32x4 raw = (u32x4){0u, 0u, 0u, 0u};
-            if (blk > 0 || key >= 128) raw = *(const u32x4*)(P + (size_t)row * INW + C_K + g * 64 + 8 * c);
+        for (int i = 0; i < 4; ++i) { const int key = (tid >> 3) + 64 * i; const u32x4 raw = kraw[i];
             float f[8] = {bflo(raw.x), bfhi(raw.x), bflo(raw.y), bfhi(raw.y), bflo(raw.z), bfhi(raw.z), bflo(raw.w), bfhi(raw.w)};
             float ss = 0.f;
 #pragma unroll
@@ -358,12 +522,8 @@
             u32x4 o; o.x = pk2(f[0] * rstd * kw0[0], f[1] * rstd * kw0[1]); o.y = pk2(f[2] * rstd * kw0[2], f[3] * rstd * kw0[3]);
             o.z = pk2(f[4] * rstd * kw1[0], f[5] * rstd * kw1[1]); o.w = pk2(f[6] * rstd * kw1[2], f[7] * rstd * kw1[3]);
             *(LAS u32x4*)(Kl + key * KL_STRIDE + c * 16) = o; }
-    }
-    {
-#pragma unroll
-        for (int i = 0; i < 4; ++i) { const int key = lane + 64 * i; const long row = base - 128 + key;
-            u32x4 raw = (u32x4){0u, 0u, 0u, 0u};
-            if (blk > 0 || key >= 128) raw = *(const u32x4*)(P + (size_t)row * INW + C_V + g * 64 + 8 * w);
+#pragma unroll
+        for (int i = 0; i < 4; ++i) { const int key = lane + 64 * i; const u32x4 raw = vraw[i];
             LAS unsigned short* vp = (LAS unsigned short*)(Vt + (8 * w) * VT_STRIDE + key * 2);
             vp[0 * (VT_STRIDE / 2)] = (unsigned short)(raw.x & 0xffffu); vp[1 * (VT_STRIDE / 2)] = (unsigned short)(raw.x >> 16);
             vp[2 * (VT_STRIDE / 2)] = (unsigned short)(raw.y & 0xffffu); vp[3 * (VT_STRIDE / 2)] = (unsigned short)(raw.y >> 16);
@@ -371,7 +531,6 @@
             vp[6 * (VT_STRIDE / 2)] = (unsigned short)(raw.w & 0xffffu); vp[7 * (VT_STRIDE / 2)] = (unsigned short)(raw.w >> 16); }
     }
     __syncthreads();
-    const f32x4 qwa0 = *(const f32x4*)(qw + 8 * fq), qwa1 = *(const f32x4*)(qw + 8 * fq + 4), qwb0 = *(const f32x4*)(qw + 32 + 8 * fq), qwb1 = *(const f32x4*)(qw + 32 + 8 * fq + 4);
 #pragma unroll
     for (int r = 0; r < 4; ++r) {
         const int h = 4 * g + r;
@@ -393,7 +552,7 @@
             const bf16x8 a0 = *(const LAS bf16x8*)kp, a1 = *(const LAS bf16x8*)(kp + 64);
             f32x4 z = (f32x4){0.f, 0.f, 0.f, 0.f};
             z = __builtin_amdgcn_mfma_f32_16x16x32_bf16(a0, qf0, z, 0, 0, 0); s[tt] = __builtin_amdgcn_mfma_f32_16x16x32_bf16(a1, qf1, z, 0, 0, 0); }
-        const float sink2 = sinks[h] * LOG2E; float mx = sink2;
+        const float sink2 = sk4[r] * LOG2E; float mx = sink2;
 #pragma unroll
         for (int tt = 0; tt < 9; ++tt)
 #pragma unroll
@@ -429,96 +588,82 @@
     __syncthreads();
 }
 
-constexpr int SW_RS = 132, SW_BYTES = 16 * SW_RS * 4;
+constexpr int SW_RS = 68, SW_TILE = 16 * SW_RS * 4, SW_BYTES = 2 * SW_TILE;
 constexpr int SSM_CH = 256, SSM_NCH = SEQ / SSM_CH, SSM_NST = SSM_CH / 16, SSM_ITEMS = 2 * 64 * SSM_NCH;
-typedef float f32x2 __attribute__((ext_vector_type(2)));
 template <bool PASSB>
 __device__ __forceinline__ void ssm_item(LAS unsigned char* wl, const Args& a, const bf16_t* P, float* E, bf16_t* Yg, int b, int g, int c, int lane) {
     const int fr = lane & 15, fq = lane >> 4;
-    const float* A_re = a.in[7]; const float* A_im = a.in[8]; const float* log_dt = a.in[9]; const float* B_re = a.in[10]; const float* B_im = a.in[11];
-    const float* C_re = a.in[12]; const float* C_im = a.in[13]; const float* D_skip = a.in[14];
-    const float dt = expf(log_dt[g]);
-    float abr, abi;
-    { const float ar = A_re[g * 64 + lane], ai = A_im[g * 64 + lane]; const float mag = expf(dt * ar); float sn, cs; sincosf(dt * ai, &sn, &cs); abr = mag * cs; abi = mag * sn; }
+    const float* D_skip = a.in[14];
+    const f32x2 ab = ((const f32x2*)(a.ws + WS_TAB))[g * 64 + lane]; const float abr = ab.x, abi = ab.y;
     bf16x8 bq[8];
 #pragma unroll
-    for (int nt = 0; nt < 8; ++nt) { const int p = 8 * nt + (fr >> 1);
-        const float ar = A_re[g * 64 + p], ai = A_im[g * 64 + p]; const float mag = expf(dt * ar); float sn, cs; sincosf(dt * ai, &sn, &cs);
-        const float nr = mag * cs - 1.0f, ni = mag * sn, den = ar * ar + ai * ai; const float cfr = (nr * ar + ni * ai) / den, cfi = (ni * ar - nr * ai) / den;
-        const float* br = B_re + ((size_t)(g * 64 + p)) * 16 + 8 * (fq & 1); const float* bi = B_im + ((size_t)(g * 64 + p)) * 16 + 8 * (fq & 1);
-        const f32x4 br0 = *(const f32x4*)br, br1 = *(const f32x4*)(br + 4), bi0 = *(const f32x4*)bi, bi1 = *(const f32x4*)(bi + 4);
-        const float m0 = (fr & 1) ? cfi : cfr, m1 = (fr & 1) ? cfr : -cfi;
-        float v[8];
-#pragma unroll
-        for (int i = 0; i < 4; ++i) { v[i] = m0 * br0[i] + m1 * bi0[i]; v[4 + i] = m0 * br1[i] + m1 * bi1[i]; }
-        if (fq >= 2) {
-#pragma unroll
-            for (int i = 0; i < 8; ++i) v[i] = v[i] - bf2f(f2bf(v[i])); }
-        u32x4 w_; w_.x = pk2(v[0], v[1]); w_.y = pk2(v[2], v[3]); w_.z = pk2(v[4], v[5]); w_.w = pk2(v[6], v[7]);
-        bq[nt] = __builtin_bit_cast(bf16x8, w_); }
-    bf16x8 cch[4], ccl[4]; float dsk[4];
+    for (int nt = 0; nt < 8; ++nt) bq[nt] = __builtin_bit_cast(bf16x8, ((const u32x4*)(a.ws + WS_TBQ))[(g * 8 + nt) * 64 + lane]);
+    bf16x8 cch[4]; float dsk[4];
     if (PASSB) {
 #pragma unroll
-        for (int ks = 0; ks < 4; ++ks) { const size_t co = ((size_t)(g * 16 + fr)) * 64 + 16 * ks + 4 * fq;
-            const f32x4 cr = *(const f32x4*)(C_re + co), ci = *(const f32x4*)(C_im + co);
-            float v[8] = {cr[0], -ci[0], cr[1], -ci[1], cr[2], -ci[2], cr[3], -ci[3]}; float lo[8];
-#pragma unroll
-            for (int i = 0; i < 8; ++i) lo[i] = v[i] - bf2f(f2bf(v[i]));
-            u32x4 wh, wl_; wh.x = pk2(v[0], v[1]); wh.y = pk2(v[2], v[3]); wh.z = pk2(v[4], v[5]); wh.w = pk2(v[6], v[7]);
-            wl_.x = pk2(lo[0], lo[1]); wl_.y = pk2(lo[2], lo[3]); wl_.z = pk2(lo[4], lo[5]); wl_.w = pk2(lo[6], lo[7]);
-            cch[ks] = __builtin_bit_cast(bf16x8, wh); ccl[ks] = __builtin_bit_cast(bf16x8, wl_); }
-#pragma unroll
-        for (int j = 0; j < 4; ++j) dsk[j] = D_skip[g * 16 + 4 * fq + j];
+        for (int ks = 0; ks < 4; ++ks) cch[ks] = __builtin_bit_cast(bf16x8, ((const u32x4*)(a.ws + WS_TCC))[((g * 4 + ks) * 2 + 0) * 64 + lane]);
+        const f32x4 dv = *(const f32x4*)(D_skip + g * 16 + 4 * fq); dsk[0] = dv[0]; dsk[1] = dv[1]; dsk[2] = dv[2]; dsk[3] = dv[3];
     }
     const long tok0 = (long)b * SEQ + (long)c * SSM_CH;
-    const bf16_t* up = P + (size_t)(tok0 + fr) * INW + C_U + 16 * g;
+    const bf16_t* ub = P + ((size_t)(b * 64 + g) * 4096 + (size_t)c * SSM_CH + fr) * 16;
     float sr = 0.f, si = 0.f;
     if (PASSB) {
         const float* Eb = E + ((size_t)(b * 64 + g) * SSM_NCH) * 128;
         float pr = abr, pi = abi;
 #pragma unroll
         for (int i = 0; i < 8; ++i) { const float nr = pr * pr - pi * pi, ni = 2.f * pr * pi; pr = nr; pi = ni; }
-        for (int cp = 0; cp < c; ++cp) { const float er = Eb[(size_t)cp * 128 + lane], ei = Eb[(size_t)cp * 128 + 64 + lane];
-            const float nr = fmaf(pr, sr, fmaf(-pi, si, er)), ni = fmaf(pr, si, fmaf(pi, sr, ei)); sr = nr; si = ni; }
-    }
-    LAS float* W = (LAS float*)wl; LAS unsigned* Wu = (LAS unsigned*)wl;
-    u32x4 ucur = *(const u32x4*)(up + 8 * (fq & 1));
-    u32x2 uucur = (u32x2){0u, 0u};
-    if (PASSB) uucur = *(const u32x2*)(up + 4 * fq);
+        float er[SSM_NCH - 1], ei[SSM_NCH - 1];
+#pragma unroll
+        for (int cp = 0; cp < SSM_NCH - 1; ++cp) { er[cp] = 0.f; ei[cp] = 0.f; if (cp < c) { er[cp] = Eb[(size_t)cp * 128 + lane]; ei[cp] = Eb[(size_t)cp * 128 + 64 + lane]; } }
+#pragma unroll
+        for (int cp = 0; cp < SSM_NCH - 1; ++cp) if (cp < c) { const float nr = fmaf(pr, sr, fmaf(-pi, si, er[cp])), ni = fmaf(pr, si, fmaf(pi, sr, ei[cp])); sr = nr; si = ni; }
+    }
+    LAS float* W0 = (LAS float*)wl; LAS float* W1 = (LAS float*)(wl + SW_TILE);
+    u32x4 uc0 = *(const u32x4*)(ub + 8 * (fq & 1)), uc1 = *(const u32x4*)(ub + 256 + 8 * (fq & 1));
+    u32x2 vc0 = (u32x2){0u, 0u}, vc1 = (u32x2){0u, 0u};
+    if (PASSB) { vc0 = *(const u32x2*)(ub + 4 * fq); vc1 = *(const u32x2*)(ub + 256 + 4 * fq); }
 #pragma unroll 1
-    for (int st = 0; st < SSM_NST; ++st) {
-        const int stn = (st + 1 < SSM_NST) ? st + 1 : st;
-        const u32x4 unext = *(const u32x4*)(up + (size_t)stn * 16 * INW + 8 * (fq & 1));
-        u32x2 uunext = (u32x2){0u, 0u};
-        if (PASSB) uunext = *(const u32x2*)(up + (size_t)stn * 16 * INW + 4 * fq);
-        const bf16x8 uf = __builtin_bit_cast(bf16x8, ucur);
-#pragma unroll
-        for (int nt = 0; nt < 8; ++nt) { f32x4 z = (f32x4){0.f, 0.f, 0.f, 0.f};
-            z = __builtin_amdgcn_mfma_f32_16x16x32_bf16(bq[nt], uf, z, 0, 0, 0);
-            *(LAS f32x4*)(W + fr * SW_RS + 16 * nt + 4 * fq) = z; }
+    for (int sp = 0; sp < SSM_NST / 2; ++sp) {
+        const int spn = (sp + 1 < SSM_NST / 2) ? sp + 1 : sp;
+        const u32x4 un0 = *(const u32x4*)(ub + (size_t)spn * 512 + 8 * (fq & 1)), un1 = *(const u32x4*)(ub + (size_t)spn * 512 + 256 + 8 * (fq & 1));
+        u32x2 vn0 = (u32x2){0u, 0u}, vn1 = (u32x2){0u, 0u};
+        if (PASSB) { vn0 = *(const u32x2*)(ub + (size_t)spn * 512 + 4 * fq); vn1 = *(const u32x2*)(ub + (size_t)spn * 512 + 256 + 4 * fq); }
+        const bf16x8 uf0 = __builtin_bit_cast(bf16x8, uc0), uf1 = __builtin_bit_cast(bf16x8, uc1);
+#pragma unroll
+        for (int nt = 0; nt < 8; ++nt) { const f32x4 z = (f32x4){0.f, 0.f, 0.f, 0.f};
+            const f32x4 r0 = __builtin_amdgcn_mfma_f32_16x16x32_bf16(bq[nt], uf0, z, 0, 0, 0);
+            const f32x4 r1 = __builtin_amdgcn_mfma_f32_16x16x32_bf16(bq[nt], uf1, z, 0, 0, 0);
+            u32x2 k0, k1; k0.x = pk2c(r0[0], r0[1]); k0.y = pk2c(r0[2], r0[3]); k1.x = pk2c(r1[0], r1[1]); k1.y = pk2c(r1[2], r1[3]);
+            *(LAS u32x2*)((LAS unsigned*)W0 + fr * SW_RS + 8 * nt + 2 * fq) = k0; *(LAS u32x2*)((LAS unsigned*)W1 + fr * SW_RS + 8 * nt + 2 * fq) = k1; }
         asm volatile("s_waitcnt lgkmcnt(0)" ::: "memory");
-        f32x2 bb[16];
-#pragma unroll
-        for (int t = 0; t < 16; ++t) bb[t] = *(const LAS f32x2*)(W + t * SW_RS + 2 * lane);
+        f32x2 b0[16], b1[16];
+#pragma unroll
+        for (int t = 0; t < 16; ++t) { const unsigned q0 = ((const LAS unsigned*)W0)[t * SW_RS + lane], q1 = ((const LAS unsigned*)W1)[t * SW_RS + lane];
+            b0[t] = (f32x2){bflo(q0), bfhi(q0)}; b1[t] = (f32x2){bflo(q1), bfhi(q1)}; }
         asm volatile("s_waitcnt lgkmcnt(0)" ::: "memory");
 #pragma unroll
         for (int t = 0; t < 16; ++t) {
-            const float nr = fmaf(abr, sr, fmaf(-abi, si, bb[t].x)), ni = fmaf(abr, si, fmaf(abi, sr, bb[t].y)); sr = nr; si = ni;
-            if (PASSB) { const unsigned hh = pk2(sr, si); const unsigned ll = pk2(sr - bflo(hh), si - bfhi(hh)); Wu[t * SW_RS + lane] = hh; Wu[t * SW_RS + 64 + lane] = ll; } }
+            const float nr = fmaf(abr, sr, fmaf(-abi, si, b0[t].x)), ni = fmaf(abr, si, fmaf(abi, sr, b0[t].y)); sr = nr; si = ni;
+            if (PASSB) ((LAS unsigned*)W0)[t * SW_RS + lane] = pk2(sr, si); }
+#pragma unroll
+        for (int t = 0; t < 16; ++t) {
+            const float nr = fmaf(abr, sr, fmaf(-abi, si, b1[t].x)), ni = fmaf(abr, si, fmaf(abi, sr, b1[t].y)); sr = nr; si = ni;
+            if (PASSB) ((LAS unsigned*)W1)[t * SW_RS + lane] = pk2(sr, si); }
         if (PASSB) {
             asm volatile("s_waitcnt lgkmcnt(0)" ::: "memory");
-            f32x4 y = (f32x4){0.f, 0.f, 0.f, 0.f};
-#pragma unroll
-            for (int ks = 0; ks < 4; ++ks) { const bf16x8 fh = *(const LAS bf16x8*)(Wu + fr * SW_RS + 16 * ks + 4 * fq), fl = *(const LAS bf16x8*)(Wu + fr * SW_RS + 64 + 16 * ks + 4 * fq);
-                y = __builtin_amdgcn_mfma_f32_16x16x32_bf16(cch[ks], fh, y, 0, 0, 0);
-                y = __builtin_amdgcn_mfma_f32_16x16x32_bf16(cch[ks], fl, y, 0, 0, 0);
-                y = __builtin_amdgcn_mfma_f32_16x16x32_bf16(ccl[ks], fh, y, 0, 0, 0); }
-            const float y0 = fgelu_tanh(y[0] + dsk[0] * bflo(uucur.x)), y1 = fgelu_tanh(y[1] + dsk[1] * bfhi(uucur.x)), y2 = fgelu_tanh(y[2] + dsk[2] * bflo(uucur.y)), y3 = fgelu_tanh(y[3] + dsk[3] * bfhi(uucur.y));
-            u32x2 ov; ov.x = pk2(y0, y1); ov.y = pk2(y2, y3);
-            *(u32x2*)(Yg + (size_t)(tok0 + 16 * st + fr) * 1024 + 16 * g + 4 * fq) = ov;
+            f32x4 y0 = (f32x4){0.f, 0.f, 0.f, 0.f}, y1 = (f32x4){0.f, 0.f, 0.f, 0.f};
+#pragma unroll
+            for (int ks = 0; ks < 4; ++ks) { const bf16x8 f0 = *(const LAS bf16x8*)((LAS unsigned*)W0 + fr * SW_RS + 16 * ks + 4 * fq), f1 = *(const LAS bf16x8*)((LAS unsigned*)W1 + fr * SW_RS + 16 * ks + 4 * fq);
+                y0 = __builtin_amdgcn_mfma_f32_16x16x32_bf16(cch[ks], f0, y0, 0, 0, 0);
+                y1 = __builtin_amdgcn_mfma_f32_16x16x32_bf16(cch[ks], f1, y1, 0, 0, 0); }
+            { const float q0 = fgelu_tanh(y0[0] + dsk[0] * bflo(vc0.x)), q1 = fgelu_tanh(y0[1] + dsk[1] * bfhi(vc0.x)), q2 = fgelu_tanh(y0[2] + dsk[2] * bflo(vc0.y)), q3 = fgelu_tanh(y0[3] + dsk[3] * bfhi(vc0.y));
+              u32x2 ov; ov.x = pk2(q0, q1); ov.y = pk2(q2, q3); *(u32x2*)(Yg + (size_t)(tok0 + 32 * sp + fr) * 1024 + 16 * g + 4 * fq) = ov; }
+            { const float q0 = fgelu_tanh(y1[0] + dsk[0] * bflo(vc1.x)), q1 = fgelu_tanh(y1[1] + dsk[1] * bfhi(vc1.x)), q2 = fgelu_tanh(y1[2] + dsk[2] * bflo(vc1.y)), q3 = fgelu_tanh(y1[3] + dsk[3] * bfhi(vc1.y));
+              u32x2 ov; ov.x = pk2(q0, q1); ov.y = pk2(q2, q3); *(u32x2*)(Yg + (size_t)(tok0 + 32 * sp + 16 + fr) * 1024 + 16 * g + 4 * fq) = ov; }
             asm volatile("s_waitcnt lgkmcnt(0)" ::: "memory");
         }
-        ucur = unext; uucur = uunext;
+        asm volatile("" ::: "memory");
+        uc0 = un0; uc1 = un1; vc0 = vn0; vc1 = vn1;
     }
     if (!PASSB) { float* Eo = E + ((size_t)((b * 64 + g) * SSM_NCH + c)) * 128; Eo[lane] = sr; Eo[64 + lane] = si; }
 }
@@ -591,6 +736,50 @@
     __syncthreads();
 }
 
+
+#define EB_CNT  3520
+#define EB_WORK 3584
+#define EB_CNT2 3648
+__device__ __forceinline__ void eb_arrive(unsigned* bar) {
+    __builtin_amdgcn_fence(__ATOMIC_RELEASE, "agent");
+    asm volatile("s_waitcnt vmcnt(0)" ::: "memory");
+    (void)xb_add(&bar[EB_CNT], 1u);
+}
+__device__ __forceinline__ void eb_wait(unsigned* bar, unsigned want) {
+    if (threadIdx.x == 0) {
+        XB_SPIN(xb_ld(&bar[EB_CNT]) < want, bar);
+        __builtin_amdgcn_fence(__ATOMIC_ACQUIRE, "agent");
+        asm volatile("s_waitcnt vmcnt(0)" ::: "memory");
+    }
+    __syncthreads();
+}
+namespace pg8 {
+struct OrderDual : StaticOrder {
+    unsigned* bar; unsigned want;
+    __device__ __forceinline__ bool next(int i, Unit& u) const { const bool ok = StaticOrder::next(i >> 1, u); u.w = i & 1; return ok; }
+    __device__ __forceinline__ void a_ready(const Unit& u) const {
+        if (u.w == 1) {
+            if (threadIdx.x < 64) {
+                unsigned sp = 0;
+                while ((unsigned)__builtin_amdgcn_readfirstlane(xb_ld(&bar[EB_CNT2])) < want) { __builtin_amdgcn_s_sleep(2); if (++sp > (1u << 22)) break; }
+                __builtin_amdgcn_fence(__ATOMIC_ACQUIRE, "agent");
+                asm volatile("s_waitcnt vmcnt(0)" ::: "memory");
+            }
+            asm volatile("" ::: "memory"); __builtin_amdgcn_s_barrier(); asm volatile("" ::: "memory");
+        }
+    }
+};
+struct OrderP1 : StaticOrder {
+    int pm3, pn3; unsigned* bar;
+    __device__ __forceinline__ void done(const Unit& u) const {
+        if (u.pm == pm3 && u.pn == pn3) {
+            asm volatile("s_waitcnt vmcnt(0)" ::: "memory"); __builtin_amdgcn_s_barrier();
+            if (threadIdx.x == 0) eb_arrive(bar);
+        }
+    }
+};
+}
+
 __global__ void __launch_bounds__(512, 2) fwd(Args a) {
     extern __shared__ __attribute__((aligned(16))) unsigned char lds_raw[];
     LAS unsigned char* lds = (LAS unsigned char*)lds_raw;
@@ -600,7 +789,7 @@
     unsigned char* ws = a.ws;
     bf16_t* WinT = (bf16_t*)(ws + WS_WIN); bf16_t* WattnT = (bf16_t*)(ws + WS_WATTN); bf16_t* WgluT = (bf16_t*)(ws + WS_WGLU); bf16_t* WssmT = (bf16_t*)(ws + WS_WSSM); bf16_t* WoutT = (bf16_t*)(ws + WS_WOUT);
     bf16_t* H = (bf16_t*)(ws + WS_H); bf16_t* AttnG = (bf16_t*)(ws + WS_ATTNG); bf16_t* Yg = (bf16_t*)(ws + WS_YG); bf16_t* P = (bf16_t*)(ws + WS_P); bf16_t* Mg = (bf16_t*)(ws + WS_MG);
-    bf16_t* T = (bf16_t*)((unsigned char*)a.out + OUT_T); float* E = (float*)((unsigned char*)a.out + OUT_E);
+    bf16_t* T = (bf16_t*)((unsigned char*)a.out + OUT_T); float* E = (float*)((unsigned char*)a.out + OUT_E); bf16_t* U2 = (bf16_t*)((unsigned char*)a.out + OUT_U2);
     const int lo = a.ph_lo, hi = a.ph_hi;
 #define IN(k) (lo <= (k) && (k) < hi)
     if (tid < 16) ((LAS unsigned*)(lds + LDS_CTL))[tid] = 0u;
@@ -611,29 +800,57 @@
 
     if (IN(0)) { p0_prologue(a, lds, wave, lane); __syncthreads(); }
     SEAM(0);
-    if (IN(1)) { pg8::Gemm g{H, WinT, MTOK, INW, DM}; pg8::StaticOrder S; S.init(MTOK, INW, G, bx); pg8::EpiProj Ep{P};
-        pg8::gemm_phase<pg8::EpiProj, pg8::StaticOrder, true, true>(lds, g, S, Ep); }
+    const bool fuse12 = (lo == 0 && hi == 7 && G == 256);
+    if (fuse12) {
+        unsigned* bw = (unsigned*)(ws + WS_BAR);
+        { pg8::Gemm g{H, WinT, MTOK, INW, DM}; pg8::OrderP1 S; S.init(MTOK, INW, G, bx); S.bar = bw; { pg8::Unit u3; S.next(3, u3); S.pm3 = u3.pm; S.pn3 = u3.pn; }
+          pg8::EpiProj Ep{P, U2};
+          pg8::gemm_phase<pg8::EpiProj, pg8::OrderP1, true, true>(lds, g, S, Ep); }
+        __syncthreads();
+        unsigned first_task = 0u; if (tid == 0) first_task = xb_add(&bw[EB_WORK], 1u);
+        if (bx >= 64) p0_weights(a, (LAS float*)(lds + wave * 16384), P0_I_IN, P0_NITEMS, (bx - 64) * 8 + wave, (G - 64) * 8, lane);
+        eb_wait(bw, (unsigned)G);
+        bool have_first = true;
+        LAS unsigned* tk = (LAS unsigned*)(lds + LDS_CTL) + 4;
+        for (;;) {
+            if (tid == 0) *tk = have_first ? first_task : xb_add(&bw[EB_WORK], 1u);
+            have_first = false;
+            __syncthreads();
+            const unsigned t = *tk;
+            __syncthreads();
+            if (t >= 512u) break;
+            if (t < 256u) { const int u = (int)t; const int g = u & 3, blk = (u >> 2) & 31, b = u >> 7; attn_unit(lds, P, AttnG, a.in[3], a.in[4], a.in[5], b, blk, g, tid); }
+            else { const int it = (int)(t - 256u) * 8 + wave; const int c = it & (SSM_NCH - 1), g = (it / SSM_NCH) & 63, b = it / (SSM_NCH * 64); ssm_item<false>(lds + wave * SW_BYTES, a, U2, E, Yg, b, g, c, lane); __syncthreads(); }
+        }
+    } else {
+    if (IN(1)) { pg8::Gemm g{H, WinT, MTOK, INW, DM}; pg8::StaticOrder S; S.init(MTOK, INW, G, bx); pg8::EpiProj Ep{P, U2};
+        pg8::gemm_phase<pg8::EpiProj, pg8::StaticOrder, true, true>(lds, g, S, Ep);
+        { const int n5 = (MTOK / 256) * (INW / 256) - 4 * G;
+          if (n5 > 0 && n5 < G && G * 4 < (MTOK / 256) * (INW / 256)) { if (bx >= n5) { __syncthreads(); p0_weights(a, (LAS float*)(lds + wave * 16384), P0_I_IN, P0_NITEMS, (bx - n5) * 8 + wave, (G - n5) * 8, lane); } }
+          else { __syncthreads(); p0_weights(a, (LAS float*)(lds + wave * 16384), P0_I_IN, P0_NITEMS, bx * 8 + wave, G * 8, lane); } }
+    }
     SEAM(1);
     if (IN(2)) {
         for (int u = bx; u < 256; u += G) { const int g = u & 3, blk = (u >> 2) & 31, b = u >> 7; attn_unit(lds, P, AttnG, a.in[3], a.in[4], a.in[5], b, blk, g, tid); }
         const int gw = bx * 8 + wave, NGW = G * 8;
-        for (int it = gw; it < SSM_ITEMS; it += NGW) { const int c = it & (SSM_NCH - 1), g = (it / SSM_NCH) & 63, b = it / (SSM_NCH * 64); ssm_item<false>(lds + wave * SW_BYTES, a, P, E, Yg, b, g, c, lane); }
+        for (int it = gw; it < SSM_ITEMS; it += NGW) { const int c = it & (SSM_NCH - 1), g = (it / SSM_NCH) & 63, b = it / (SSM_NCH * 64); ssm_item<false>(lds + wave * SW_BYTES, a, U2, E, Yg, b, g, c, lane); }
         __syncthreads();
+    }
     }
     SEAM(2);
     if (IN(3)) {
         const int gw = bx * 8 + wave, NGW = G * 8;
-        for (int it = gw; it < SSM_ITEMS; it += NGW) { const int c = it & (SSM_NCH - 1), g = (it / SSM_NCH) & 63, b = it / (SSM_NCH * 64); ssm_item<true>(lds + wave * SW_BYTES, a, P, E, Yg, b, g, c, lane); }
+        for (int it = gw; it < SSM_ITEMS; it += NGW) { const int c = it & (SSM_NCH - 1), g = (it / SSM_NCH) & 63, b = it / (SSM_NCH * 64); ssm_item<true>(lds + wave * SW_BYTES, a, U2, E, Yg, b, g, c, lane); }
         __syncthreads();
-        pg8::Gemm g{AttnG, WattnT, MTOK, DM, 1024}; pg8::StaticOrder S; S.init(MTOK, DM, G, bx); pg8::EpiYa Ep{P, Mg};
-        pg8::gemm_phase<pg8::EpiYa, pg8::StaticOrder, true, true>(lds, g, S, Ep);
     }
     SEAM(3);
+    const bool split45 = (lo == 0 && hi == 7 && G == 256);
     if (IN(4)) { pg8::Gemm g{Yg, WgluT, MTOK, DM, 1024}; pg8::StaticOrder S; S.init(MTOK, DM, G, bx); pg8::EpiGlu Ep{P, T, a.in[16]};
-        pg8::gemm_phase<pg8::EpiGlu, pg8::StaticOrder, true, true>(lds, g, S, Ep); }
-    SEAM(4);
-    if (IN(5)) { pg8::Gemm g{T, WssmT, MTOK, DM, 1024}; pg8::StaticOrder S; S.init(MTOK, DM, G, bx); pg8::EpiYs Ep{P, Mg};
-        pg8::gemm_phase<pg8::EpiYs, pg8::StaticOrder, true, true>(lds, g, S, Ep); }
+        pg8::gemm_phase<pg8::EpiGlu, pg8::StaticOrder, true, true>(lds, g, S, Ep);
+        if (split45 && tid == 0) { __builtin_amdgcn_fence(__ATOMIC_RELEASE, "agent"); asm volatile("s_waitcnt vmcnt(0)" ::: "memory"); (void)xb_add(&((unsigned*)(ws + WS_BAR))[EB_CNT2], 1u); } }
+    if (!split45) SEAM(4);
+    if (IN(5)) { pg8::Gemm g{AttnG, WattnT, MTOK, DM, 1024, T, WssmT}; pg8::OrderDual S; S.init(MTOK, DM, G, bx); S.bar = (unsigned*)(ws + WS_BAR); S.want = split45 ? (unsigned)G : 0u; pg8::EpiDual Ep{P, Mg};
+        pg8::gemm_phase<pg8::EpiDual, pg8::OrderDual, true, true>(lds, g, S, Ep); }
     SEAM(5);
     if (IN(6)) { pg8::Gemm g{Mg, WoutT, MTOK, DM, DM}; pg8::StaticOrder S; S.init(MTOK, DM, G, bx); pg8::EpiOut Ep{a.in[0], a.out};
         pg8::gemm_phase<pg8::EpiOut, pg8::StaticOrder, true, true>(lds, g, S, Ep); }
```
